# Kernel optimization log

Hardware: AMD Instinct MI355X
Metric: run time of the kernel (lower is better)

The kernel has to match this reference:

```python
"""Hybrid streaming encoder trunk (2 layers), one inference step for two request groups.

Each layer is a single adaLN-modulated mixer sub-layer with DeepNorm post-normalisation:
  shift, scale, gate = Linear(SiLU(c))
  h   = LN(x) * (1 + scale) + shift
  p   = h @ W_in  -> [pool value | pool gate | ssd z | ssd xBC | ssd dt]
  a   = PoolMixer(pool value) * SiLU(pool gate)          (2048 channels, 4 groups, windows 2/4/8/16)
  s   = GatedRMSNorm(SSD(conv(xBC), dt) + D*x, z)      (6144 channels, 96 heads, 8 B/C groups)
  x   = LN(alpha * x + gate * ([a | s] @ W_out))
Every mixer is strictly causal per frame (hence chunk-causal).

Inputs:
  x_prompt  (BATCH, SEQ, D_MODEL)          first SEQ frames of BATCH new streams (positions 0..SEQ-1)
  x_sample  (DEC_BATCH, DEC_SEQ, D_MODEL)  next frames of DEC_BATCH running streams (positions PAST_LEN..)
  state_pool (DEPTH, DEC_BATCH, 15, W_POOL)        last 15 pool-branch input rows
  state_conv (DEPTH, DEC_BATCH, 3, CONV_DIM)       last 3 pre-conv xBC rows
  state_ssm  (DEPTH, DEC_BATCH, SSD_HEADS, SSD_HEAD_DIM, SSD_STATE)  SSD recurrent state
  c_prompt (BATCH, D_MODEL), c_sample (DEC_BATCH, D_MODEL) conditioning vectors
  weights stacked over a leading DEPTH axis.
Outputs (tuple):
  y_prompt (BATCH, SEQ, D_MODEL), y_sample (DEC_BATCH, DEC_SEQ, D_MODEL),
  new_pool_prompt (DEPTH, BATCH, 15, W_POOL), new_conv_prompt (DEPTH, BATCH, 3, CONV_DIM),
  new_ssm_prompt (DEPTH, BATCH, SSD_HEADS, SSD_HEAD_DIM, SSD_STATE),
  new_pool_sample (DEPTH, DEC_BATCH, 15, W_POOL), new_conv_sample (DEPTH, DEC_BATCH, 3, CONV_DIM),
  new_ssm_sample (DEPTH, DEC_BATCH, SSD_HEADS, SSD_HEAD_DIM, SSD_STATE)
"""
import math
import jax, jax.numpy as jnp
from jax import lax

D_MODEL = 4096
BATCH = 4
SEQ = 2048
DEPTH = 2
DEC_BATCH = 16
DEC_SEQ = 32
PAST_LEN = 1024

CHUNK = 64
D_INNER = 2 * D_MODEL
W_POOL = D_INNER // 4
POOL_WINDOWS = (2, 4, 8, 16)
N_POOL_GROUPS = len(POOL_WINDOWS)
POOL_GW = W_POOL // N_POOL_GROUPS
POOL_HIST = max(POOL_WINDOWS) - 1
W_SSD = D_INNER - W_POOL
SSD_HEAD_DIM = 64
SSD_HEADS = W_SSD // SSD_HEAD_DIM
SSD_GROUPS = 8
SSD_HPG = SSD_HEADS // SSD_GROUPS
SSD_STATE = 128
CONV_W = 4
CONV_DIM = W_SSD + 2 * SSD_GROUPS * SSD_STATE
IN_DIM = 2 * W_POOL + W_SSD + CONV_DIM + SSD_HEADS
ALPHA = (2 * DEPTH) ** 0.25
BETA = (8 * DEPTH) ** -0.25
LN_EPS = 1e-5
RMS_EPS = 1e-5


def layer_norm(x):
    x32 = x.astype(jnp.float32)
    mu = jnp.mean(x32, axis=-1, keepdims=True)
    var = jnp.mean(jnp.square(x32 - mu), axis=-1, keepdims=True)
    return (x32 - mu) * lax.rsqrt(var + LN_EPS)


def pool_mixer(u, prev, start_pos, w_pool, pool_scale):
    """Multi-scale trailing mean minus token. u (b,L,W_POOL), prev (b,15,W_POOL)."""
    b, L, _ = u.shape
    full = jnp.concatenate([prev.astype(u.dtype), u], axis=1)
    new_prev = full[:, -POOL_HIST:]
    f32 = full.astype(jnp.float32).reshape(b, POOL_HIST + L, N_POOL_GROUPS, POOL_GW)
    cs = jnp.concatenate([jnp.zeros_like(f32[:, :1]), jnp.cumsum(f32, axis=1)], axis=1)
    end = cs[:, POOL_HIST + 1:]
    pos = start_pos + jnp.arange(L)
    means = []
    for g, w in enumerate(POOL_WINDOWS):
        s = end[:, :, g] - cs[:, POOL_HIST + 1 - w: POOL_HIST + 1 - w + L, g]
        cnt = jnp.minimum(pos + 1, w).astype(jnp.float32)
        means.append(s / cnt[None, :, None])
    mean = jnp.stack(means, axis=2)
    pooled = mean - f32[:, POOL_HIST:]
    out = jnp.einsum('blgc,gcd->blgd', pooled, w_pool.astype(jnp.float32)).reshape(b, L, W_POOL)
    return out * pool_scale.astype(jnp.float32), new_prev


def causal_conv(u, prev, w, bias):
    """Depthwise causal conv width CONV_W + SiLU. u (b,L,C), prev (b,CONV_W-1,C)."""
    L = u.shape[1]
    full = jnp.concatenate([prev.astype(u.dtype), u], axis=1)
    new_prev = full[:, -(CONV_W - 1):]
    f32 = full.astype(jnp.float32)
    w32 = w.astype(jnp.float32)
    out = sum(f32[:, k:k + L] * w32[k] for k in range(CONV_W)) + bias.astype(jnp.float32)
    return jax.nn.silu(out), new_prev


def ssd_scan(xh, dt, A, Bm, Cm, h0):
    """Mamba-2 SSD, exact per-token recurrence computed in blocks of CHUNK.
    xh (b,L,G,K,P), dt (b,L,G,K), A (G,K), Bm/Cm (b,L,G,N), h0 (b,G,K,P,N)."""
    b, L = xh.shape[:2]
    nc = -(-L // CHUNK)
    pad = nc * CHUNK - L
    padt = lambda t: jnp.pad(t, [(0, 0), (0, pad)] + [(0, 0)] * (t.ndim - 2))
    a = padt(dt * A)
    xdt = padt(xh * dt[..., None])
    Bp, Cp = padt(Bm), padt(Cm)
    chunk = lambda t: t.reshape((b, nc, CHUNK) + t.shape[2:])
    a, xdt, Bc, Cc = chunk(a), chunk(xdt), chunk(Bp), chunk(Cp)
    a_cs = jnp.cumsum(a, axis=2)
    seg = a_cs[:, :, :, None] - a_cs[:, :, None, :]
    tril = jnp.tril(jnp.ones((CHUNK, CHUNK), dtype=bool))[None, None, :, :, None, None]
    Lmat = jnp.exp(jnp.where(tril, seg, -jnp.inf))
    CB = jnp.einsum('bclgn,bcsgn->bclsg', Cc, Bc)
    y_diag = jnp.einsum('bclsg,bclsgk,bcsgkp->bclgkp', CB, Lmat, xdt)
    decay = jnp.exp(a_cs[:, :, -1:] - a_cs)
    states = jnp.einsum('bcsgn,bcsgk,bcsgkp->bcgkpn', Bc, decay, xdt)
    chunk_decay = jnp.exp(a_cs[:, :, -1])

    def step(h, inp):
        dec, st = inp
        return dec[..., None, None] * h + st, h

    h_final, h_prev = lax.scan(step, h0.astype(jnp.float32),
                               (jnp.moveaxis(chunk_decay, 1, 0), jnp.moveaxis(states, 1, 0)))
    h_prev = jnp.moveaxis(h_prev, 0, 1)
    y_off = jnp.einsum('bclgn,bcgkpn,bclgk->bclgkp', Cc, h_prev, jnp.exp(a_cs))
    y = (y_diag + y_off).reshape((b, nc * CHUNK) + xh.shape[2:])[:, :L]
    return y, h_final


def trunk_layer(x, c, pool_prev, conv_prev, ssm_prev, start_pos,
                w_ada, b_ada, w_in, w_pool, pool_scale, conv_w, conv_b,
                dt_bias, a_log, d_skip, ssd_norm_w, w_out, ln_g, ln_b):
    b, L, _ = x.shape
    mod = (jnp.einsum('bd,de->be', jax.nn.silu(c), w_ada) + b_ada).astype(jnp.float32)
    shift, scale, gate = jnp.split(mod, 3, axis=-1)
    h = (layer_norm(x) * (1.0 + scale[:, None]) + shift[:, None]).astype(x.dtype)
    proj = jnp.einsum('bld,de->ble', h, w_in)
    u_pool, g_pool, z, xbc, dt_raw = jnp.split(
        proj, [W_POOL, 2 * W_POOL, 2 * W_POOL + W_SSD, 2 * W_POOL + W_SSD + CONV_DIM], axis=-1)
    pool_out, new_pool = pool_mixer(u_pool, pool_prev, start_pos, w_pool, pool_scale)
    pool_out = pool_out * jax.nn.silu(g_pool.astype(jnp.float32))
    xbc_c, new_conv = causal_conv(xbc, conv_prev, conv_w, conv_b)
    xs, Bm, Cm = jnp.split(xbc_c, [W_SSD, W_SSD + SSD_GROUPS * SSD_STATE], axis=-1)
    dt = jax.nn.softplus(dt_raw.astype(jnp.float32) + dt_bias.astype(jnp.float32))
    A = -jnp.exp(a_log.astype(jnp.float32))
    xh = xs.reshape(b, L, SSD_GROUPS, SSD_HPG, SSD_HEAD_DIM)
    y, new_ssm = ssd_scan(xh, dt.reshape(b, L, SSD_GROUPS, SSD_HPG), A.reshape(SSD_GROUPS, SSD_HPG),
                          Bm.reshape(b, L, SSD_GROUPS, SSD_STATE), Cm.reshape(b, L, SSD_GROUPS, SSD_STATE),
                          ssm_prev.reshape(b, SSD_GROUPS, SSD_HPG, SSD_HEAD_DIM, SSD_STATE))
    y = y + d_skip.astype(jnp.float32).reshape(SSD_GROUPS, SSD_HPG)[:, :, None] * xh
    y = y.reshape(b, L, W_SSD) * jax.nn.silu(z.astype(jnp.float32))
    yg = y.reshape(b, L, SSD_GROUPS, W_SSD // SSD_GROUPS)
    yg = yg * lax.rsqrt(jnp.mean(jnp.square(yg), axis=-1, keepdims=True) + RMS_EPS)
    ssd_out = yg.reshape(b, L, W_SSD) * ssd_norm_w.astype(jnp.float32)
    mixed = jnp.concatenate([pool_out, ssd_out], axis=-1).astype(x.dtype)
    o = jnp.einsum('ble,ed->bld', mixed, w_out).astype(jnp.float32)
    r = ALPHA * x.astype(jnp.float32) + gate[:, None] * o
    x_new = (layer_norm(r) * ln_g.astype(jnp.float32) + ln_b.astype(jnp.float32)).astype(x.dtype)
    return x_new, new_pool, new_conv, new_ssm.reshape(b, SSD_HEADS, SSD_HEAD_DIM, SSD_STATE)


def setup_inputs(seed: int = 0) -> dict:
    key = jax.random.key(seed)
    ks = jax.random.split(key, 24)
    f32 = jnp.float32
    nrm = lambda k, s, sc: jax.random.normal(k, s, f32) * sc
    dt0 = jnp.exp(jax.random.uniform(ks[15], (DEPTH, SSD_HEADS), f32) * (math.log(0.1) - math.log(0.001))
                  + math.log(0.001))
    return {
        "x_prompt": nrm(ks[0], (BATCH, SEQ, D_MODEL), 1.0),
        "x_sample": nrm(ks[1], (DEC_BATCH, DEC_SEQ, D_MODEL), 1.0),
        "state_pool": nrm(ks[2], (DEPTH, DEC_BATCH, POOL_HIST, W_POOL), 1.0),
        "state_conv": nrm(ks[3], (DEPTH, DEC_BATCH, CONV_W - 1, CONV_DIM), 1.0),
        "state_ssm": nrm(ks[4], (DEPTH, DEC_BATCH, SSD_HEADS, SSD_HEAD_DIM, SSD_STATE), 0.1),
        "c_prompt": nrm(ks[5], (BATCH, D_MODEL), 1.0),
        "c_sample": nrm(ks[6], (DEC_BATCH, D_MODEL), 1.0),
        "w_ada": nrm(ks[7], (DEPTH, D_MODEL, 3 * D_MODEL), 0.5 * D_MODEL ** -0.5),
        "b_ada": nrm(ks[8], (DEPTH, 3 * D_MODEL), 0.01),
        "w_in": nrm(ks[9], (DEPTH, D_MODEL, IN_DIM), D_MODEL ** -0.5),
        "w_pool": nrm(ks[10], (DEPTH, N_POOL_GROUPS, POOL_GW, POOL_GW), POOL_GW ** -0.5),
        "pool_scale": 1.0 + nrm(ks[11], (DEPTH, W_POOL), 0.02),
        "conv_w": nrm(ks[12], (DEPTH, CONV_W, CONV_DIM), 0.4),
        "conv_b": nrm(ks[13], (DEPTH, CONV_DIM), 0.01),
        "dt_bias": dt0 + jnp.log(-jnp.expm1(-dt0)),
        "a_log": jnp.log(jax.random.uniform(ks[16], (DEPTH, SSD_HEADS), f32, 1.0, 16.0)),
        "d_skip": 1.0 + nrm(ks[17], (DEPTH, SSD_HEADS), 0.1),
        "ssd_norm_w": 1.0 + nrm(ks[18], (DEPTH, W_SSD), 0.02),
        "w_out": nrm(ks[19], (DEPTH, D_INNER, D_MODEL), BETA * D_INNER ** -0.5),
        "ln_g": 1.0 + nrm(ks[20], (DEPTH, D_MODEL), 0.02),
        "ln_b": nrm(ks[21], (DEPTH, D_MODEL), 0.01),
    }


def reference(x_prompt, x_sample, state_pool, state_conv, state_ssm, c_prompt, c_sample,
              w_ada, b_ada, w_in, w_pool, pool_scale, conv_w, conv_b,
              dt_bias, a_log, d_skip, ssd_norm_w, w_out, ln_g, ln_b):
    nb = x_prompt.shape[0]
    yp, ys = x_prompt, x_sample
    pp, pc, psm, sp, sc, ssm = [], [], [], [], [], []
    for l in range(DEPTH):
        params = (w_ada[l], b_ada[l], w_in[l], w_pool[l], pool_scale[l], conv_w[l], conv_b[l],
                  dt_bias[l], a_log[l], d_skip[l], ssd_norm_w[l], w_out[l], ln_g[l], ln_b[l])
        yp, a1, a2, a3 = trunk_layer(
            yp, c_prompt,
            jnp.zeros((nb, POOL_HIST, W_POOL), x_prompt.dtype),
            jnp.zeros((nb, CONV_W - 1, CONV_DIM), x_prompt.dtype),
            jnp.zeros((nb, SSD_HEADS, SSD_HEAD_DIM, SSD_STATE), jnp.float32),
            0, *params)
        ys, b1, b2, b3 = trunk_layer(ys, c_sample, state_pool[l], state_conv[l], state_ssm[l],
                                     PAST_LEN, *params)
        pp.append(a1); pc.append(a2); psm.append(a3)
        sp.append(b1); sc.append(b2); ssm.append(b3)
    return (yp, ys, jnp.stack(pp), jnp.stack(pc), jnp.stack(psm),
            jnp.stack(sp), jnp.stack(sc), jnp.stack(ssm))
```

## Files before the change

kernel.hip:

```cpp
#include <hip/hip_runtime.h>
#include <cstdio>
#include <cstdint>
namespace pg8 {
#define PG8_LAS __attribute__((address_space(3)))
typedef unsigned short bf16_t;
typedef short bf16x8 __attribute__((ext_vector_type(8)));
typedef float f32x4 __attribute__((ext_vector_type(4)));
typedef unsigned u32x4 __attribute__((ext_vector_type(4)));
constexpr int BM = 256, BK = 64, HALF = 128, HTB = HALF * BK * 2  , STAGE_BYTES = 8 * HTB, NXCD = 8, WGM = 8;

__host__ __device__ __forceinline__ int lds_byte(int r, int c) { const int st = (r >> 4) * 2 + (c >> 5), rr = r & 15, cc = c & 31, ob = rr * 64 + cc * 2; return st * 1024 + (ob ^ (((ob >> 9) & 1) << 5)); }
__host__ __device__ __forceinline__ void stage_rc(int b, int& R, int& C) { const int st = b / 1024, sb = b % 1024, swz = sb ^ (((sb >> 9) & 1) << 5); R = (st >> 1) * 16 + swz / 64; C = (st & 1) * 32 + (swz % 64) / 2; }
__host__ __device__ __forceinline__ int perm32(int rho) { const int n = rho >> 4, i = rho & 15; return 8 * (i >> 2) + 4 * n + (i & 3); }

struct Unit { int pm, pn, g; };
struct Gemm { const bf16_t* A; const bf16_t* Bt; int M, N, K, lda, ldb; size_t a_goff, b_goff; };

struct StaticOrder {
    int nM, nN, nwg, G, c;
    __host__ __device__ void init(int M, int N, int G_, int c_) { nM = M / BM; nN = N / BM; nwg = nM * nN; G = G_; c = c_; }
    __host__ __device__ bool next(int i, Unit& u) const {
        const long L = (long)i * G + c; if (L >= nwg) return false;
        int wgid = (int)L; { const int q = nwg / NXCD, r = nwg % NXCD, xcd = wgid % NXCD, off = wgid / NXCD; wgid = (xcd < r ? xcd * (q + 1) : r * (q + 1) + (xcd - r) * q) + off; }
        const int nig = WGM * nN, gid = wgid / nig, fm = gid * WGM, gsz = (nM - fm) < WGM ? (nM - fm) : WGM;
        u.pm = fm + ((wgid % nig) % gsz); u.pn = (wgid % nig) / gsz; u.g = 0; return true;
    }
    __device__ __forceinline__ void a_ready(const Unit&) const {}
    __device__ __forceinline__ void done(const Unit&) const {}
};
struct GroupOrder {
    int nM, nN, ng, G, c;
    __host__ __device__ void init(int M, int N, int ng_, int G_, int c_) { nM = M / BM; nN = N / BM; ng = ng_; G = G_; c = c_; }
    __host__ __device__ bool next(int i, Unit& u) const {
        const long L = (long)i * G + c; if (L >= (long)nM * nN * ng) return false;
        const int per = nM * nN, l = (int)L; u.g = l / per; const int r = l % per; u.pm = r % nM; u.pn = r / nM; return true;
    }
    __device__ __forceinline__ void a_ready(const Unit&) const {}
    __device__ __forceinline__ void done(const Unit&) const {}
};

__device__ __forceinline__ unsigned cvt_pk_bf16(float lo, float hi) { unsigned r; asm volatile("v_cvt_pk_bf16_f32 %0, %1, %2" : "=v"(r) : "v"(lo), "v"(hi)); return r; }
__device__ __forceinline__ float silu_f(float x) { return x * __builtin_amdgcn_rcpf(1.0f + __expf(-x)); }

struct EpiF32 {
    static constexpr bool PERM = false, AFTER_DRAIN = false;
    float* C; int ldc;
    __device__ __forceinline__ void operator()(const f32x4 (&acc)[2][2][4][2], const Unit& u, int wr, int wc, int fr, int fq) const {
        const int row0 = u.pm * BM + wr * 64 + fr, col0 = u.pn * BM + wc * 32 + 4 * fq;
#pragma unroll
        for (int ai = 0; ai < 2; ++ai)
#pragma unroll
            for (int m = 0; m < 4; ++m) { float* rowp = C + (size_t)(row0 + ai * HALF + m * 16) * ldc + col0;
#pragma unroll
                for (int bj = 0; bj < 2; ++bj)
#pragma unroll
                    for (int n = 0; n < 2; ++n) *(f32x4*)(rowp + bj * HALF + n * 16) = acc[ai][bj][m][n]; }
    }
};
struct EpiPool {
    static constexpr bool PERM = true, AFTER_DRAIN = false;
    bf16_t* O; int ldo; const float* gp; int ldp; const float* pscale;
    __device__ __forceinline__ void operator()(const f32x4 (&acc)[2][2][4][2], const Unit& u, int wr, int wc, int fr, int fq) const {
        const int row0 = u.pm * BM + wr * 64 + fr, col0 = u.g * 512 + u.pn * BM + wc * 32 + 8 * fq;
        f32x4 ps[2][2];
#pragma unroll
        for (int bj = 0; bj < 2; ++bj)
#pragma unroll
            for (int n = 0; n < 2; ++n) ps[bj][n] = *(const f32x4*)(pscale + col0 + bj * HALF + 4 * n);
#pragma unroll
        for (int ai = 0; ai < 2; ++ai)
#pragma unroll
            for (int m = 0; m < 4; ++m) { const size_t row = (size_t)(row0 + ai * HALF + m * 16);
#pragma unroll
                for (int bj = 0; bj < 2; ++bj) { const int c = col0 + bj * HALF;
                    const f32x4 g0 = *(const f32x4*)(gp + row * ldp + c), g1 = *(const f32x4*)(gp + row * ldp + c + 4);
                    f32x4 v0 = acc[ai][bj][m][0] * ps[bj][0], v1 = acc[ai][bj][m][1] * ps[bj][1];
#pragma unroll
                    for (int j = 0; j < 4; ++j) { v0[j] *= silu_f(g0[j]); v1[j] *= silu_f(g1[j]); }
                    u32x4 w; w.x = cvt_pk_bf16(v0[0], v0[1]); w.y = cvt_pk_bf16(v0[2], v0[3]); w.z = cvt_pk_bf16(v1[0], v1[1]); w.w = cvt_pk_bf16(v1[2], v1[3]);
                    *(u32x4*)(O + row * ldo + c) = w; } }
    }
};
struct EpiResid {
    static constexpr bool PERM = false, AFTER_DRAIN = false;
    float* R; int ldr; const float* xp; const float* xs; const float* gate; int ldg; float alpha;
    __device__ __forceinline__ void operator()(const f32x4 (&acc)[2][2][4][2], const Unit& u, int wr, int wc, int fr, int fq) const {
        const int row0 = u.pm * BM + wr * 64 + fr, col0 = u.pn * BM + wc * 32 + 4 * fq;
#pragma unroll
        for (int ai = 0; ai < 2; ++ai)
#pragma unroll
            for (int m = 0; m < 4; ++m) { const int row = row0 + ai * HALF + m * 16;
                const int b = row < 8192 ? (row >> 11) : 4 + ((row - 8192) >> 5);
                const float* xr = row < 8192 ? xp + (size_t)row * 4096 : xs + (size_t)(row - 8192) * 4096;
                const float* gr = gate + (size_t)b * ldg; float* rr = R + (size_t)row * ldr;
#pragma unroll
                for (int bj = 0; bj < 2; ++bj)
#pragma unroll
                    for (int n = 0; n < 2; ++n) { const int c = col0 + bj * HALF + n * 16;
                        const f32x4 xv = *(const f32x4*)(xr + c), gv = *(const f32x4*)(gr + c);
                        *(f32x4*)(rr + c) = xv * alpha + gv * acc[ai][bj][m][n]; } }
    }
};

template <class Epi, class Sched, bool ALIGN_EPI = false, bool SP2 = false>
__device__ __forceinline__ void gemm_phase(PG8_LAS unsigned char* lds, const Gemm g, const Sched& S, const Epi& E, const int tid) {
    const int wid = __builtin_amdgcn_readfirstlane(tid >> 6), lane = tid & 63, wr = wid >> 2, wc = wid & 3, fr = lane & 15, fq = lane >> 4;
    const int K = g.K, nt = K / BK;
    unsigned voffA[2], voffB[2];
#pragma unroll
    for (int i = 0; i < 2; ++i) { int R, C; stage_rc(tid * 16 + i * 8192, R, C); const int Rb = Epi::PERM ? ((R & ~31) + perm32(R & 31)) : R;
        voffA[i] = (unsigned)(R * g.lda + C) * 2u; voffB[i] = (unsigned)(Rb * g.ldb + C) * 2u; }
    const size_t kstep = (size_t)(BK * 2);
    const size_t hstepA = (size_t)HALF * g.lda * 2, hstepB = (size_t)HALF * g.ldb * 2;
    const size_t tstepA = 2 * hstepA, tstepB = 2 * hstepB;
    const unsigned ldsw = (unsigned)wid * 1024u;
    const int aoff = lds_byte(wr * 64 + fr, fq * 8), boff = lds_byte(wc * 32 + fr, fq * 8);
#define PG8_SA(b, h) (((b) * 2 + (h)) * HTB)
#define PG8_SB(b, h) ((4 + (b) * 2 + (h)) * HTB)
#define PG8_STAGE(bufoff, gbase, voff) do { _Pragma("unroll") for (int _i = 0; _i < 2; ++_i) \
        __builtin_amdgcn_global_load_lds((const unsigned*)((const char*)(gbase) + (voff)[_i]), (PG8_LAS unsigned*)(lds + (bufoff) + ldsw + _i * 8192), 16, 0, 0); } while (0)
#define PG8_LDA(dst, b, h) do { _Pragma("unroll") for (int m = 0; m < 4; ++m) _Pragma("unroll") for (int k = 0; k < 2; ++k) dst[m][k] = *(const PG8_LAS bf16x8*)(lds + PG8_SA(b, h) + aoff + m * 2048 + k * 1024); } while (0)
#define PG8_LDB(dst, b, h) do { _Pragma("unroll") for (int n = 0; n < 2; ++n) _Pragma("unroll") for (int k = 0; k < 2; ++k) dst[n][k] = *(const PG8_LAS bf16x8*)(lds + PG8_SB(b, h) + boff + n * 2048 + k * 1024); } while (0)
#define PG8_MMA(ai, bj, At, Bt) do { __builtin_amdgcn_s_setprio(1); _Pragma("unroll") for (int m = 0; m < 4; ++m) _Pragma("unroll") for (int n = 0; n < 2; ++n) _Pragma("unroll") for (int k = 0; k < 2; ++k) \
        acc[ai][bj][m][n] = __builtin_amdgcn_mfma_f32_16x16x32_bf16(Bt[n][k], At[m][k], acc[ai][bj][m][n], 0, 0, 0); __builtin_amdgcn_s_setprio(0); } while (0)
#define PG8_WAIT_V(n) asm volatile("s_waitcnt vmcnt(" #n ")" ::: "memory")
#define PG8_WAIT_L(n) asm volatile("s_waitcnt lgkmcnt(" #n ")" ::: "memory")
#define PG8_BAR __builtin_amdgcn_s_barrier()
#define PG8_SCHED __builtin_amdgcn_sched_barrier(0)
    Unit cur, nxt; int ui = 0;
    if (!S.next(0, cur)) return;
    f32x4 acc[2][2][4][2];
#pragma unroll
    for (int a = 0; a < 2; ++a)
#pragma unroll
        for (int b = 0; b < 2; ++b)
#pragma unroll
            for (int m = 0; m < 4; ++m)
#pragma unroll
                for (int n = 0; n < 2; ++n) acc[a][b][m][n] = (f32x4){0.f, 0.f, 0.f, 0.f};
    bf16x8 At[4][2], B0[2][2], B1[2][2];
    const char* cA = (const char*)g.A + (size_t)cur.g * g.a_goff * 2 + (size_t)cur.pm * tstepA; const char* cB = (const char*)g.Bt + (size_t)cur.g * g.b_goff * 2 + (size_t)cur.pn * tstepB;
    S.a_ready(cur);
    if constexpr (SP2) {
        PG8_STAGE(PG8_SB(0, 0), cB, voffB); PG8_STAGE(PG8_SB(0, 1), cB + hstepB, voffB); PG8_STAGE(PG8_SA(0, 0), cA, voffA); PG8_STAGE(PG8_SA(0, 1), cA + hstepA, voffA);
        if (wr == 1) PG8_BAR;
        PG8_WAIT_V(2); PG8_BAR;
        PG8_STAGE(PG8_SB(1, 0), cB + kstep, voffB); PG8_STAGE(PG8_SA(1, 0), cA + kstep, voffA); PG8_STAGE(PG8_SB(1, 1), cB + hstepB + kstep, voffB);
        PG8_WAIT_V(6); PG8_BAR;
    } else {
        PG8_STAGE(PG8_SB(0, 0), cB, voffB); PG8_STAGE(PG8_SA(0, 0), cA, voffA); PG8_STAGE(PG8_SB(0, 1), cB + hstepB, voffB); PG8_STAGE(PG8_SA(0, 1), cA + hstepA, voffA);
        if (wr == 1) PG8_BAR;
        PG8_WAIT_V(4); PG8_BAR;
        PG8_STAGE(PG8_SB(1, 0), cB + kstep, voffB); PG8_STAGE(PG8_SA(1, 0), cA + kstep, voffA); PG8_STAGE(PG8_SB(1, 1), cB + hstepB + kstep, voffB);
        PG8_WAIT_V(6); PG8_BAR;
    }
    for (;;) {
        const bool has_next = S.next(ui + 1, nxt);
        const char* nA = has_next ? (const char*)g.A + (size_t)nxt.g * g.a_goff * 2 + (size_t)nxt.pm * tstepA : cA; const char* nB = has_next ? (const char*)g.Bt + (size_t)nxt.g * g.b_goff * 2 + (size_t)nxt.pn * tstepB : cB;
        for (int t = 0; t < nt; t += 2) {
            const bool last = (t == nt - 2);
            const char* a1 = cA + (size_t)(t + 1) * kstep;
            const char* a2 = last ? nA : cA + (size_t)(t + 2) * kstep; const char* b2 = last ? nB : cB + (size_t)(t + 2) * kstep;
            const char* a3 = a2 + kstep; const char* b3 = b2 + kstep;
            if (last && has_next) S.a_ready(nxt);
            if constexpr (SP2) {
            PG8_LDB(B0, 0, 0); PG8_LDB(B1, 0, 1); PG8_SCHED; PG8_LDA(At, 0, 0); PG8_STAGE(PG8_SA(1, 1), a1 + hstepA, voffA);
            PG8_WAIT_V(8); PG8_WAIT_L(0); PG8_BAR; PG8_MMA(0, 0, At, B0); PG8_MMA(0, 1, At, B1); PG8_BAR; PG8_SCHED;
            PG8_LDA(At, 0, 1); PG8_STAGE(PG8_SB(0, 0), b2, voffB); PG8_STAGE(PG8_SB(0, 1), b2 + hstepB, voffB); PG8_STAGE(PG8_SA(0, 0), a2, voffA);
            PG8_WAIT_V(8); PG8_WAIT_L(0); PG8_BAR; PG8_MMA(1, 0, At, B0); PG8_MMA(1, 1, At, B1); PG8_BAR; PG8_SCHED;
            PG8_LDB(B0, 1, 0); PG8_LDB(B1, 1, 1); PG8_SCHED; PG8_LDA(At, 1, 0); PG8_STAGE(PG8_SA(0, 1), a2 + hstepA, voffA);
            PG8_WAIT_V(8); PG8_WAIT_L(0); PG8_BAR; PG8_MMA(0, 0, At, B0); PG8_MMA(0, 1, At, B1); PG8_BAR; PG8_SCHED;
            PG8_LDA(At, 1, 1); PG8_STAGE(PG8_SB(1, 0), b3, voffB); PG8_STAGE(PG8_SB(1, 1), b3 + hstepB, voffB); PG8_STAGE(PG8_SA(1, 0), a3, voffA);
            PG8_WAIT_V(8); PG8_WAIT_L(0); PG8_BAR; PG8_MMA(1, 0, At, B0); PG8_MMA(1, 1, At, B1); PG8_BAR; PG8_SCHED;
            } else {
            PG8_LDB(B0, 0, 0); PG8_SCHED; PG8_LDA(At, 0, 0); PG8_STAGE(PG8_SA(1, 1), a1 + hstepA, voffA);
            PG8_WAIT_L(8); PG8_BAR; PG8_WAIT_L(0); PG8_MMA(0, 0, At, B0); PG8_BAR; PG8_SCHED;
            PG8_LDB(B1, 0, 1); PG8_STAGE(PG8_SB(0, 0), b2, voffB);
            PG8_BAR; PG8_WAIT_L(0); PG8_MMA(0, 1, At, B1); PG8_BAR;
            PG8_LDA(At, 0, 1); PG8_STAGE(PG8_SA(0, 0), a2, voffA);
            PG8_BAR; PG8_WAIT_L(0); PG8_MMA(1, 0, At, B0); PG8_BAR; PG8_SCHED;
            PG8_STAGE(PG8_SB(0, 1), b2 + hstepB, voffB);
            PG8_WAIT_V(6); PG8_BAR; PG8_MMA(1, 1, At, B1); PG8_BAR;
            PG8_LDB(B0, 1, 0); PG8_SCHED; PG8_LDA(At, 1, 0); PG8_STAGE(PG8_SA(0, 1), a2 + hstepA, voffA);
            PG8_WAIT_L(8); PG8_BAR; PG8_WAIT_L(0); PG8_MMA(0, 0, At, B0); PG8_BAR; PG8_SCHED;
            PG8_LDB(B1, 1, 1); PG8_STAGE(PG8_SB(1, 0), b3, voffB);
            PG8_BAR; PG8_WAIT_L(0); PG8_MMA(0, 1, At, B1); PG8_BAR;
            PG8_LDA(At, 1, 1); PG8_STAGE(PG8_SA(1, 0), a3, voffA);
            PG8_BAR; PG8_WAIT_L(0); PG8_MMA(1, 0, At, B0); PG8_BAR; PG8_SCHED;
            PG8_STAGE(PG8_SB(1, 1), b3 + hstepB, voffB);
            PG8_WAIT_V(6); PG8_BAR; PG8_MMA(1, 1, At, B1); PG8_BAR;
            }
        }
        if constexpr (ALIGN_EPI) { if (wr == 0) PG8_BAR; }
        if constexpr (!Epi::AFTER_DRAIN) { E(acc, cur, wr, wc, fr, fq); S.done(cur); }
        if (!has_next) break;
#pragma unroll
        for (int a = 0; a < 2; ++a)
#pragma unroll
            for (int b = 0; b < 2; ++b)
#pragma unroll
                for (int m = 0; m < 4; ++m)
#pragma unroll
                    for (int n = 0; n < 2; ++n) acc[a][b][m][n] = (f32x4){0.f, 0.f, 0.f, 0.f};
        cur = nxt; cA = nA; cB = nB; ++ui;
        if constexpr (ALIGN_EPI) { if (wr == 1) PG8_BAR; }
    }
    PG8_WAIT_V(0);
    if constexpr (!ALIGN_EPI) { if (wr == 0) PG8_BAR; }
    PG8_BAR;
    if constexpr (Epi::AFTER_DRAIN) { E.fused(acc, cur, wr, wc, fr, fq, lds, wid, lane); S.done(cur); }
#undef PG8_SA
#undef PG8_SB
#undef PG8_STAGE
#undef PG8_LDA
#undef PG8_LDB
#undef PG8_MMA
#undef PG8_WAIT_V
#undef PG8_WAIT_L
#undef PG8_BAR
#undef PG8_SCHED
}
}

constexpr int DM = 4096, NBP = 4, SEQ = 2048, NBS = 16, DSEQ = 32, PAST = 1024;
constexpr int MP = NBP * SEQ, MS = NBS * DSEQ, M = MP + MS, NBT = NBP + NBS;
constexpr int WPOOL = 2048, WSSD = 6144, HD = 64, NH = 96, NS = 128, CONVD = 8192, IN_DIM = 18528, NPAD = 18688, DIN = 8192;
constexpr int C_U = 0, C_G = 2048, C_Z = 4096, C_X = 10240, C_B = C_X + 6144, C_C = C_B + 1024, C_DT = 18432;
constexpr float LN_EPS = 1e-5f, RMS_EPS = 1e-5f, ALPHA = 1.41421356237f;
constexpr size_t O_Y = 0, O_PP = 35651584, O_CP = 35897344, O_SP = 36093952, O_PS = 42385408, O_CS = 43368448, O_SS = 44154880, O_END = 69320704;
constexpr size_t MiB = 1u << 20;
constexpr size_t WS_CTL = 0, CTL_ZERO_BYTES = 1 * MiB, WS_MODF = 1 * MiB, WS_WIN = 4 * MiB, WIN_L = 146 * MiB, WS_WOUT = 296 * MiB, WOUT_L = 64 * MiB, WS_WP = 424 * MiB,
                 WS_H = 428 * MiB, WS_PROJ = 496 * MiB, WS_XBC = 1117 * MiB, WS_POOLED = 1253 * MiB, WS_DTV = 1287 * MiB, WS_YG = 1291 * MiB, WS_MIXED = 1495 * MiB,
                 WS_R = 1631 * MiB, WS_X1 = 1767 * MiB, WS_END = 1903 * MiB;
static_assert((size_t)NPAD * DM * 2 == WIN_L && (size_t)DM * DIN * 2 == WOUT_L && WS_PROJ + (size_t)M * NPAD * 4 <= WS_XBC, "ws map");
constexpr int CW_BAR = 4096;
constexpr int RING_BYTES = 131072, LDSCTL_OFF = RING_BYTES, MISC_OFF = LDSCTL_OFF + 320, LDS_BYTES = 155648;
constexpr int NWAVES = 8;
constexpr int NPHASE = 14;

#define GAS __attribute__((address_space(1)))
#define LAS __attribute__((address_space(3)))
typedef unsigned short bf16;
typedef unsigned v4u __attribute__((ext_vector_type(4)));
typedef unsigned v2u __attribute__((ext_vector_type(2)));
typedef float f32x4 __attribute__((ext_vector_type(4)));
typedef float f32x2 __attribute__((ext_vector_type(2)));
#define LDS_WAIT() asm volatile("s_waitcnt lgkmcnt(0)" ::: "memory")
#define VM_WAIT() asm volatile("s_waitcnt vmcnt(0)" ::: "memory")
__device__ __forceinline__ unsigned f2bf(float f) { unsigned u = __builtin_bit_cast(unsigned, f); return (u + 0x7fffu + ((u >> 16) & 1u)) >> 16; }
__device__ __forceinline__ unsigned pk2(float lo, float hi) { return f2bf(lo) | (f2bf(hi) << 16); }
__device__ __forceinline__ float bf2f(unsigned short b) { return __builtin_bit_cast(float, ((unsigned)b) << 16); }
__device__ __forceinline__ float silu(float x) { return x / (1.0f + __expf(-x)); }
__device__ __forceinline__ float wave_sum(float v) {
#pragma unroll
    for (int o = 1; o < 64; o <<= 1) v += __shfl_xor(v, o);
    return v;
}

#define XB_TMO      128
#define XB_XCNT(j)  (256  + 64 * (j))
#define XB_XSUB(j)  (1280 + 64 * (j))
#define XB_XGEN(j)  (2304 + 64 * (j))
#define XB_TOP      3328
#define XB_TOPGEN   3392
#define XCD_BAR_WORDS 3456
#define XB_SPIN_CAP (1u << 18)
__device__ __forceinline__ unsigned xb_ld(unsigned* p)              { return __hip_atomic_load(p, __ATOMIC_RELAXED, __HIP_MEMORY_SCOPE_AGENT); }
__device__ __forceinline__ unsigned xb_add(unsigned* p, unsigned v) { return __hip_atomic_fetch_add(p, v, __ATOMIC_RELAXED, __HIP_MEMORY_SCOPE_AGENT); }
__device__ __forceinline__ unsigned xb_xcc_id() { return (unsigned)__builtin_amdgcn_s_getreg((3 << 11) | 20) & 0xFu; }
#define XB_SPIN(cond, bar) do { unsigned _sp = 0; while (cond) { __builtin_amdgcn_s_sleep(1); \
    if ((++_sp & 255u) == 0u) { if (xb_ld(&(bar)[XB_TMO])) break; if (_sp > XB_SPIN_CAP) { atomicAdd(&(bar)[XB_TMO], 1u); break; } } } } while (0)
struct XcdBarrier { unsigned* bar; unsigned x; volatile LAS unsigned* st; };
__device__ __forceinline__ XcdBarrier xcd_barrier_post(unsigned* bar, volatile LAS unsigned* st) {
    XcdBarrier b; b.bar = bar; b.x = xb_xcc_id(); b.st = st;
    if (threadIdx.x == 0) (void)xb_add(&bar[XB_XCNT(b.x)], 1u);
    return b;
}
__device__ __forceinline__ void xcd_barrier_complete(unsigned* bar, unsigned x, unsigned& nloc, unsigned& nx) {
    const unsigned G = gridDim.x * gridDim.y * gridDim.z;
    unsigned sum, cnt, mine, sp = 0u;
    for (;;) {
        sum = 0u; cnt = 0u; mine = 0u;
#pragma unroll
        for (unsigned j = 0; j < 16; ++j) { const unsigned c = xb_ld(&bar[XB_XCNT(j)]); sum += c; cnt += (c > 0u) ? 1u : 0u; mine = (j == x) ? c : mine; }
        if (sum == G) break;
        __builtin_amdgcn_s_sleep(1);
        if ((++sp & 255u) == 0u) { if (xb_ld(&bar[XB_TMO])) break; if (sp > XB_SPIN_CAP) { atomicAdd(&bar[XB_TMO], 1u); break; } }
    }
    nloc = mine > 0u ? mine : 1u; nx = cnt > 0u ? cnt : 1u;
}
__device__ __forceinline__ void xcd_barrier(const XcdBarrier& b) {
    asm volatile("s_waitcnt vmcnt(0)" ::: "memory");
    __syncthreads();
    if (threadIdx.x == 0) {
        unsigned* bar = b.bar;
        __builtin_amdgcn_s_waitcnt(0);
        unsigned nloc = b.st[0], nx = b.st[1];
        if (nloc == 0u) { xcd_barrier_complete(bar, b.x, nloc, nx); b.st[0] = nloc; b.st[1] = nx; }
        const unsigned old = xb_add(&bar[XB_XSUB(b.x)], 1u);
        const unsigned gen = old / nloc;
        if (old + 1u == (gen + 1u) * nloc) {
            __builtin_amdgcn_fence(__ATOMIC_RELEASE, "agent");
            asm volatile("s_waitcnt vmcnt(0)" ::: "memory");
            const unsigned og = xb_add(&bar[XB_TOP], 1u);
            const unsigned tg = og / nx;
            if (og + 1u == (tg + 1u) * nx) xb_add(&bar[XB_TOPGEN], 1u);
            else XB_SPIN(xb_ld(&bar[XB_TOPGEN]) == tg, bar);
            __builtin_amdgcn_fence(__ATOMIC_ACQUIRE, "agent");
            xb_add(&bar[XB_XGEN(b.x)], 1u);
            asm volatile("s_waitcnt vmcnt(0)" ::: "memory");
        } else {
            XB_SPIN(xb_ld(&bar[XB_XGEN(b.x)]) == gen, bar);
            __builtin_amdgcn_fence(__ATOMIC_ACQUIRE, "agent");
            asm volatile("s_waitcnt vmcnt(0)" ::: "memory");
        }
    }
    __syncthreads();
}

struct Args { const float* in[21]; float* out; unsigned char* ws; int ph_lo, ph_hi; };

__device__ __forceinline__ void p0_transpose_item(const float* W, int N, bf16* WT, int ldt, LAS float* scr, int kb, int nb, int lane) {
    const int k0 = 64 * kb, n0 = 32 * nb;
#pragma unroll 8
    for (int i = 0; i < 32; ++i) { const int kk = 2 * i + (lane >> 5); scr[kk * 33 + (lane & 31)] = W[(size_t)(k0 + kk) * N + n0 + (lane & 31)]; }
    LDS_WAIT(); asm volatile("" ::: "memory");
    const int c = lane & 7;
#pragma unroll
    for (int j = 0; j < 4; ++j) { const int n = (lane >> 3) + 8 * j; const LAS float* s = scr + (8 * c) * 33 + n;
        v4u o; o.x = pk2(s[0 * 33], s[1 * 33]); o.y = pk2(s[2 * 33], s[3 * 33]); o.z = pk2(s[4 * 33], s[5 * 33]); o.w = pk2(s[6 * 33], s[7 * 33]);
        *(GAS v4u*)(WT + (size_t)(n0 + n) * ldt + k0 + 8 * c) = o; }
    LDS_WAIT(); asm volatile("" ::: "memory");
}
__device__ __forceinline__ void p0_mod_item(const Args& a, LAS unsigned char* lds, int item, int tid, int lane, int wave) {
    const int l = item >> 7, cb = item & 127, e0 = cb * 96;
    const float* W = a.in[7] + (size_t)l * DM * 3 * DM;
    const float* cp = a.in[5]; const float* cs = a.in[6];
    LAS float* sl = (LAS float*)(lds + wave * 8192);
    f32x2 acc[20];
#pragma unroll
    for (int b = 0; b < 20; ++b) acc[b] = (f32x2){0.f, 0.f};
    const bool act = lane < 48;
    for (int ch = 0; ch < 8; ++ch) {
        const int d0 = wave * 512 + ch * 64;
#pragma unroll
        for (int b = 0; b < 20; ++b) { const float c = b < 4 ? cp[b * DM + d0 + lane] : cs[(b - 4) * DM + d0 + lane]; sl[lane * 20 + b] = c / (1.0f + expf(-c)); }
        LDS_WAIT(); asm volatile("" ::: "memory");
        for (int r = 0; r < 64; r += 8) {
            f32x2 wv[8];
#pragma unroll
            for (int j = 0; j < 8; ++j) wv[j] = act ? *(const f32x2*)(W + (size_t)(d0 + r + j) * (3 * DM) + e0 + 2 * lane) : (f32x2){0.f, 0.f};
#pragma unroll
            for (int j = 0; j < 8; ++j) { const LAS f32x4* sp = (const LAS f32x4*)(sl + (r + j) * 20);
#pragma unroll
                for (int q = 0; q < 5; ++q) { const f32x4 s4 = sp[q];
#pragma unroll
                    for (int c = 0; c < 4; ++c) acc[q * 4 + c] += wv[j] * s4[c]; } }
        }
        LDS_WAIT(); asm volatile("" ::: "memory");
    }
    LAS float* red = (LAS float*)(lds + 65536 + wave * 7680);
    if (act) {
#pragma unroll
        for (int b = 0; b < 20; ++b) *(LAS f32x2*)(red + b * 96 + 2 * lane) = acc[b]; }
    __syncthreads();
    float* modf = (float*)(a.ws + WS_MODF);
    for (int idx = tid; idx < 20 * 96; idx += NWAVES * 64) { float s = 0.f;
#pragma unroll
        for (int w = 0; w < 8; ++w) s += ((LAS float*)(lds + 65536 + w * 7680))[idx];
        const int b = idx / 96, e = idx % 96; modf[(size_t)(l * 20 + b) * (3 * DM) + e0 + e] = s + a.in[8][(size_t)l * 3 * DM + e0 + e]; }
    __syncthreads();
}
__device__ __forceinline__ void p0_prologue(const Args& a, LAS unsigned char* lds, int G, int bid, int tid, int lane, int wave) {
    for (int it = bid; it < 256; it += G) p0_mod_item(a, lds, it, tid, lane, wave);
    LAS float* scr = (LAS float*)(lds + wave * 16384);
    const int gw = bid * NWAVES + wave, NGW = G * NWAVES;
    constexpr int I_IN = 64 * 579, I_OUT = 128 * 128, I_P = 8 * 16;
    constexpr int NITEMS = 2 * I_IN + 2 * I_OUT + 8 * I_P;
    for (int it = gw; it < NITEMS; it += NGW) {
        int r = it;
        if (r < 2 * I_IN) { const int l = r / I_IN; r -= l * I_IN; p0_transpose_item(a.in[9] + (size_t)l * DM * IN_DIM, IN_DIM, (bf16*)(a.ws + WS_WIN + l * WIN_L), DM, scr, r / 579, r % 579, lane); continue; } r -= 2 * I_IN;
        if (r < 2 * I_OUT) { const int l = r / I_OUT; r -= l * I_OUT; p0_transpose_item(a.in[18] + (size_t)l * DIN * DM, DM, (bf16*)(a.ws + WS_WOUT + l * WOUT_L), DIN, scr, r / 128, r % 128, lane); continue; } r -= 2 * I_OUT;
        { const int lg = r / I_P; r -= lg * I_P; p0_transpose_item(a.in[10] + (size_t)lg * 512 * 512, 512, (bf16*)(a.ws + WS_WP) + (size_t)lg * 512 * 512, 512, scr, r / 16, r % 16, lane); }
    }
    for (int i = bid * NWAVES * 64 + tid; i < 2 * (NPAD - IN_DIM) * (DM / 8); i += G * NWAVES * 64) { const int l = i / ((NPAD - IN_DIM) * (DM / 8)), r = i % ((NPAD - IN_DIM) * (DM / 8));
        *(GAS v4u*)((bf16*)(a.ws + WS_WIN + l * WIN_L) + (size_t)IN_DIM * DM + (size_t)r * 8) = (v4u){0u, 0u, 0u, 0u}; }
}

__device__ __forceinline__ void row_stats(const f32x4 (&v)[16], float& mean, float& rstd) {
    float s = 0.f;
#pragma unroll
    for (int j = 0; j < 16; ++j) s += (v[j].x + v[j].y) + (v[j].z + v[j].w);
    mean = wave_sum(s) * (1.f / DM); float q = 0.f;
#pragma unroll
    for (int j = 0; j < 16; ++j) { const f32x4 d = v[j] - mean; q += (d.x * d.x + d.y * d.y) + (d.z * d.z + d.w * d.w); }
    rstd = 1.f / sqrtf(wave_sum(q) * (1.f / DM) + LN_EPS);
}
__device__ __forceinline__ int batch_of(int m) { return m < MP ? (m >> 11) : NBP + ((m - MP) >> 5); }
__device__ __forceinline__ void mod_row_to_bf16(const f32x4 (&v)[16], const float* md, bf16* hrow, int lane) {
    float mean, rstd; row_stats(v, mean, rstd);
#pragma unroll
    for (int j = 0; j < 16; ++j) { const f32x4 sh = ((const f32x4*)md)[lane + 64 * j], sc = ((const f32x4*)(md + DM))[lane + 64 * j];
        const f32x4 o = (v[j] - mean) * rstd * (sc + 1.0f) + sh;
        ((GAS v2u*)hrow)[lane + 64 * j] = (v2u){pk2(o.x, o.y), pk2(o.z, o.w)}; }
}
__device__ __forceinline__ void phase_a(const Args& a, int G, int bid, int lane, int wave) {
    const int gw = bid * NWAVES + wave, NGW = G * NWAVES;
    const float* modf = (const float*)(a.ws + WS_MODF); bf16* H = (bf16*)(a.ws + WS_H);
    for (int m = gw; m < M; m += NGW) {
        const float* xr = m < MP ? a.in[0] + (size_t)m * DM : a.in[1] + (size_t)(m - MP) * DM;
        f32x4 v[16];
#pragma unroll
        for (int j = 0; j < 16; ++j) v[j] = ((const f32x4*)xr)[lane + 64 * j];
        mod_row_to_bf16(v, modf + (size_t)batch_of(m) * 3 * DM, H + (size_t)m * DM, lane);
    }
}
__device__ __forceinline__ void phase_g(const Args& a, int l, int G, int bid, int lane, int wave) {
    const int gw = bid * NWAVES + wave, NGW = G * NWAVES;
    const float* modf = (const float*)(a.ws + WS_MODF); bf16* H = (bf16*)(a.ws + WS_H);
    const float* R = (const float*)(a.ws + WS_R); float* xo = l == 0 ? (float*)(a.ws + WS_X1) : a.out + O_Y;
    const float* lg = a.in[19] + (size_t)l * DM; const float* lb = a.in[20] + (size_t)l * DM;
    for (int m = gw; m < M; m += NGW) {
        f32x4 v[16];
#pragma unroll
        for (int j = 0; j < 16; ++j) v[j] = ((const f32x4*)(R + (size_t)m * DM))[lane + 64 * j];
        float mean, rstd; row_stats(v, mean, rstd);
#pragma unroll
        for (int j = 0; j < 16; ++j) { v[j] = (v[j] - mean) * rstd * ((const f32x4*)lg)[lane + 64 * j] + ((const f32x4*)lb)[lane + 64 * j];
            ((GAS f32x4*)(xo + (size_t)m * DM))[lane + 64 * j] = v[j]; }
        if (l == 0) mod_row_to_bf16(v, modf + (size_t)(NBT + batch_of(m)) * 3 * DM, H + (size_t)m * DM, lane);
    }
}
__device__ __forceinline__ f32x4 pool_hist(const float* pc, const float* st, bool samp, int t) {
    if (t >= 0) return *(const f32x4*)(pc + (size_t)t * NPAD);
    if (samp) return *(const f32x4*)(st + (size_t)(15 + t) * WPOOL);
    return (f32x4){0.f, 0.f, 0.f, 0.f};
}
__device__ __forceinline__ void phase_c(const Args& a, int l, int G, int bid, int tid) {
    const float* proj = (const float*)(a.ws + WS_PROJ);
    for (int it = bid; it < 272 * 5; it += G) {
        const int seg = it / 5, cblk = it % 5, m0 = seg * 32;
        const bool samp = m0 >= MP; const int b = samp ? (m0 - MP) >> 5 : m0 >> 11, t0 = samp ? 0 : (m0 & 2047), L = samp ? DSEQ : SEQ;
        if (cblk == 0) {
            const int j0 = 4 * tid, w = 2 << (j0 >> 9);
            const float* pc = proj + (size_t)(m0 - t0) * NPAD + C_U + j0;
            const float* st = a.in[2] + (size_t)(l * NBS + b) * 15 * WPOOL + j0;
            bf16* po = (bf16*)(a.ws + WS_POOLED) + (size_t)m0 * WPOOL + j0;
            float* no = a.out + (samp ? O_PS : O_PP) + (size_t)(l * (samp ? NBS : NBP) + b) * 15 * WPOOL + j0;
            f32x4 S = (f32x4){0.f, 0.f, 0.f, 0.f};
            for (int i = 1; i < w; ++i) S += pool_hist(pc, st, samp, t0 - i);
            for (int r = 0; r < 32; ++r) { const int t = t0 + r; const f32x4 u = pool_hist(pc, st, samp, t); S += u;
                const int pos = (samp ? PAST : 0) + t; const float cnt = (float)(pos + 1 < w ? pos + 1 : w);
                const f32x4 p = S / cnt - u;
                *(GAS v2u*)(po + (size_t)r * WPOOL) = (v2u){pk2(p.x, p.y), pk2(p.z, p.w)};
                S -= pool_hist(pc, st, samp, t - w + 1);
                if (t >= L - 15) *(GAS f32x4*)(no + (size_t)(t - (L - 15)) * WPOOL) = u; }
        } else {
            const int j0 = (cblk - 1) * 2048 + 4 * tid;
            const float* cw = a.in[12] + (size_t)l * 4 * CONVD + j0;
            const f32x4 w0 = *(const f32x4*)cw, w1 = *(const f32x4*)(cw + CONVD), w2 = *(const f32x4*)(cw + 2 * CONVD), w3 = *(const f32x4*)(cw + 3 * CONVD), bs = *(const f32x4*)(a.in[13] + (size_t)l * CONVD + j0);
            const float* pc = proj + (size_t)m0 * NPAD + C_X + j0;
            f32x4 p3 = (f32x4){0.f, 0.f, 0.f, 0.f}, p2 = p3, p1 = p3;
            if (samp) { const float* st = a.in[3] + (size_t)(l * NBS + b) * 3 * CONVD + j0; p3 = *(const f32x4*)st; p2 = *(const f32x4*)(st + CONVD); p1 = *(const f32x4*)(st + 2 * CONVD); }
            else if (t0 != 0) { p3 = *(const f32x4*)(pc - 3 * (size_t)NPAD); p2 = *(const f32x4*)(pc - 2 * (size_t)NPAD); p1 = *(const f32x4*)(pc - (size_t)NPAD); }
            bf16* xo = (bf16*)(a.ws + WS_XBC) + (size_t)m0 * CONVD + j0;
            float* no = a.out + (samp ? O_CS : O_CP) + (size_t)(l * (samp ? NBS : NBP) + b) * 3 * CONVD + j0;
            for (int r = 0; r < 32; ++r) { const f32x4 cur = *(const f32x4*)(pc + (size_t)r * NPAD);
                f32x4 o = w0 * p3 + w1 * p2 + w2 * p1 + w3 * cur + bs;
                o.x = silu(o.x); o.y = silu(o.y); o.z = silu(o.z); o.w = silu(o.w);
                *(GAS v2u*)(xo + (size_t)r * CONVD) = (v2u){pk2(o.x, o.y), pk2(o.z, o.w)};
                const int t = t0 + r; if (t >= L - 3) *(GAS f32x4*)(no + (size_t)(t - (L - 3)) * CONVD) = cur;
                p3 = p2; p2 = p1; p1 = cur; }
        }
    }
    float* dtv = (float*)(a.ws + WS_DTV);
    for (int i = bid * NWAVES * 64 + tid; i < M * NH; i += G * NWAVES * 64) { const int m = i / NH, h = i % NH;
        const float x = proj[(size_t)m * NPAD + C_DT + h] + a.in[14][l * NH + h];
        dtv[(size_t)h * M + m] = fmaxf(x, 0.f) + log1pf(expf(-fabsf(x))); }
}
typedef short s16x4 __attribute__((ext_vector_type(4)));
typedef short s16x8 __attribute__((ext_vector_type(8)));
constexpr int SSD_STAGE = 49152, SSD_XX = 0, SSD_BS = 16384, SSD_CS = 32768, SSD_HB = 98304, SSD_TAB = 135168;
__device__ __forceinline__ unsigned off_b(unsigned row, unsigned ch) { return 256u * row + 16u * (ch ^ (((row & 3u) << 2) | ((row >> 2) & 3u))); }
__device__ __forceinline__ s16x8 tr_frag(LAS unsigned char* img, int lane, int c, int ks) {
    const unsigned g = (unsigned)lane >> 4, qq = ((unsigned)lane & 15u) >> 2, pp = (unsigned)lane & 3u;
    const unsigned a0 = off_b(32u * ks + 8u * g + qq, 2u * c + (pp >> 1)) + 8u * (pp & 1u), a1 = off_b(32u * ks + 8u * g + 4u + qq, 2u * c + (pp >> 1)) + 8u * (pp & 1u);
    const s16x4 lo = __builtin_amdgcn_ds_read_tr16_b64_v4i16((LAS s16x4*)(img + a0)), hi = __builtin_amdgcn_ds_read_tr16_b64_v4i16((LAS s16x4*)(img + a1));
    return __builtin_shufflevector(lo, hi, 0, 1, 2, 3, 4, 5, 6, 7);
}
__device__ __forceinline__ s16x8 row_frag(LAS unsigned char* img, int row, int ch) { return *(const LAS s16x8*)(img + off_b((unsigned)row, (unsigned)ch)); }
__device__ __forceinline__ float ex2(float x) { return __builtin_amdgcn_exp2f(x); }
__device__ __forceinline__ unsigned scale_pk(unsigned v, float w) { return pk2(bf2f((unsigned short)(v & 0xffffu)) * w, bf2f((unsigned short)(v >> 16)) * w); }

__device__ __forceinline__ void ssd_unit(const Args& a, LAS unsigned char* lds, int l, int unit, int tid) {
    const int lane = tid & 63, wave = __builtin_amdgcn_readfirstlane(tid >> 6), r16 = lane & 15, q = lane >> 4;
    const int lt = wave & 3, ph = wave >> 2;
    const bool samp = unit >= NBP * NH; const int u2 = samp ? unit - NBP * NH : unit; const int b = u2 / NH, h = u2 % NH, g = h / 12;
    const int nchunk = samp ? 1 : SEQ / 64, vr = samp ? DSEQ : 64, mbase = samp ? MP + b * DSEQ : b * SEQ;
    const float A2 = -expf(a.in[15][l * NH + h]) * 1.44269504089f, Dk = a.in[16][l * NH + h];
    const bf16* xbc = (const bf16*)(a.ws + WS_XBC); const float* proj = (const float*)(a.ws + WS_PROJ); const float* dtt = (const float*)(a.ws + WS_DTV) + (size_t)h * M + mbase; float* yg = (float*)(a.ws + WS_YG);
    const int xrow = tid >> 3, xch = tid & 7, brow = tid >> 4, bch = tid & 15;
    const int lrow = 16 * lt + r16;
    v4u xr, br[2], cr[2]; f32x4 zr[2]; float dtl;
    const v4u zero4 = (v4u){0u, 0u, 0u, 0u};
#define SSD_LOAD(c) do { const size_t m0_ = (size_t)mbase + 64 * (size_t)(c); \
        xr = xrow < vr ? *(const v4u*)(xbc + (m0_ + xrow) * CONVD + h * HD + 8 * xch) : zero4; \
        _Pragma("unroll") for (int i_ = 0; i_ < 2; ++i_) { const int row_ = brow + 32 * i_; const bf16* rp_ = xbc + (m0_ + row_) * CONVD + WSSD + g * NS + 8 * bch; \
            br[i_] = row_ < vr ? *(const v4u*)rp_ : zero4; cr[i_] = row_ < vr ? *(const v4u*)(rp_ + 1024) : zero4; } \
        _Pragma("unroll") for (int j_ = 0; j_ < 2; ++j_) zr[j_] = lrow < vr ? *(const f32x4*)(proj + (m0_ + lrow) * NPAD + C_Z + h * HD + 16 * (2 * ph + j_) + 4 * q) : (f32x4){0.f, 0.f, 0.f, 0.f}; \
        dtl = lane < vr ? dtt[64 * (c) + lane] : 0.f; } while (0)
#define SSD_STAGE_WRITE(i_) do { LAS float* tb_ = (LAS float*)(lds + SSD_TAB + (2 * wave + (i_)) * 1024); float cs_ = dtl * A2; \
        _Pragma("unroll") for (int o_ = 1; o_ < 64; o_ <<= 1) { const float t_ = __shfl_up(cs_, o_); cs_ += lane >= o_ ? t_ : 0.f; } \
        const float tot_ = __shfl(cs_, 63); tb_[lane] = cs_; tb_[64 + lane] = dtl; tb_[128 + lane] = dtl * ex2(tot_ - cs_); \
        LDS_WAIT(); asm volatile("" ::: "memory"); \
        LAS unsigned char* st_ = lds + (i_) * SSD_STAGE; const float w_ = tb_[128 + xrow]; \
        *(LAS v4u*)(st_ + SSD_XX + off_b(xrow, xch)) = xr; \
        *(LAS v4u*)(st_ + SSD_XX + off_b(xrow, 8 + xch)) = (v4u){scale_pk(xr.x, w_), scale_pk(xr.y, w_), scale_pk(xr.z, w_), scale_pk(xr.w, w_)}; \
        _Pragma("unroll") for (int i2_ = 0; i2_ < 2; ++i2_) { *(LAS v4u*)(st_ + SSD_BS + off_b(brow + 32 * i2_, bch)) = br[i2_]; *(LAS v4u*)(st_ + SSD_CS + off_b(brow + 32 * i2_, bch)) = cr[i2_]; } } while (0)
#define SSD_BAR() do { asm volatile("s_waitcnt lgkmcnt(0)" ::: "memory"); __builtin_amdgcn_s_barrier(); asm volatile("" ::: "memory"); } while (0)

    f32x4 Hacc[2][2];
#pragma unroll
    for (int i = 0; i < 2; ++i)
#pragma unroll
        for (int j = 0; j < 2; ++j) Hacc[i][j] = samp ? *(const f32x4*)(a.in[4] + ((size_t)((l * NBS + b) * NH + h) * HD + 16 * (2 * ph + j) + r16) * NS + 16 * (2 * lt + i) + 4 * q) : (f32x4){0.f, 0.f, 0.f, 0.f};
    SSD_LOAD(0);
    f32x4 zc[2] = {zr[0], zr[1]};
    SSD_STAGE_WRITE(0);
#define SSD_HWRITE(i_) do { LAS unsigned char* hb_ = lds + SSD_HB + (i_) * 16384; \
        _Pragma("unroll") for (int i2_ = 0; i2_ < 2; ++i2_) _Pragma("unroll") for (int j2_ = 0; j2_ < 2; ++j2_) { const f32x4 v_ = Hacc[i2_][j2_]; \
            *(LAS v2u*)(hb_ + off_b(16 * (2 * ph + j2_) + r16, 2 * (2 * lt + i2_) + (q >> 1)) + 8 * (q & 1)) = (v2u){pk2(v_.x, v_.y), pk2(v_.z, v_.w)}; } } while (0)
    SSD_HWRITE(0);
    SSD_BAR();
    for (int c = 0; c < nchunk; ++c) {
        const bool more = c + 1 < nchunk;
        if (more) SSD_LOAD(c + 1);
        LAS unsigned char* st = lds + (c & 1) * SSD_STAGE; LAS unsigned char* hb = lds + SSD_HB + (c & 1) * 16384; LAS float* tb = (LAS float*)(lds + SSD_TAB + (2 * wave + (c & 1)) * 1024);
        s16x8 cf[4];
#pragma unroll
        for (int kk = 0; kk < 4; ++kk) cf[kk] = row_frag(st + SSD_CS, lrow, 4 * kk + q);
        f32x4 acc[2] = {(f32x4){0.f, 0.f, 0.f, 0.f}, (f32x4){0.f, 0.f, 0.f, 0.f}};
#pragma unroll
        for (int j = 0; j < 2; ++j)
#pragma unroll
            for (int kk = 0; kk < 4; ++kk) acc[j] = __builtin_amdgcn_mfma_f32_16x16x32_bf16(row_frag(hb, 16 * (2 * ph + j) + r16, 4 * kk + q), cf[kk], acc[j], 0, 0, 0);
        const float acl = tb[lrow], el = ex2(acl);
        acc[0] = acc[0] * el; acc[1] = acc[1] * el;
#pragma unroll
        for (int k2 = 0; k2 < 2; ++k2) if (k2 <= (lt >> 1)) {
            f32x4 gx = (f32x4){0.f, 0.f, 0.f, 0.f}, gy = gx;
            const int sx = 32 * k2 + 8 * (r16 >> 2) + (r16 & 3);
#pragma unroll
            for (int kk = 0; kk < 4; ++kk) { gx = __builtin_amdgcn_mfma_f32_16x16x32_bf16(row_frag(st + SSD_BS, sx, 4 * kk + q), cf[kk], gx, 0, 0, 0);
                                             gy = __builtin_amdgcn_mfma_f32_16x16x32_bf16(row_frag(st + SSD_BS, sx + 4, 4 * kk + q), cf[kk], gy, 0, 0, 0); }
            const int s0 = 32 * k2 + 8 * q;
            const f32x4 as0 = *(const LAS f32x4*)(tb + s0), as1 = *(const LAS f32x4*)(tb + s0 + 4), d0 = *(const LAS f32x4*)(tb + 64 + s0), d1 = *(const LAS f32x4*)(tb + 64 + s0 + 4);
#pragma unroll
            for (int e = 0; e < 4; ++e) { gx[e] = (s0 + e <= lrow) ? gx[e] * ex2(acl - as0[e]) * d0[e] : 0.f; gy[e] = (s0 + 4 + e <= lrow) ? gy[e] * ex2(acl - as1[e]) * d1[e] : 0.f; }
            const s16x8 gms = __builtin_bit_cast(s16x8, (v4u){pk2(gx[0], gx[1]), pk2(gx[2], gx[3]), pk2(gy[0], gy[1]), pk2(gy[2], gy[3])});
#pragma unroll
            for (int j = 0; j < 2; ++j) acc[j] = __builtin_amdgcn_mfma_f32_16x16x32_bf16(tr_frag(st + SSD_XX, lane, 2 * ph + j, k2), gms, acc[j], 0, 0, 0);
        }
#pragma unroll
        for (int j = 0; j < 2; ++j) { const int p0 = 16 * (2 * ph + j) + 4 * q;
            const v2u xw = *(const LAS v2u*)(st + SSD_XX + off_b(lrow, p0 >> 3) + 2 * (p0 & 7));
            f32x4 y = acc[j] + Dk * (f32x4){bf2f((unsigned short)(xw.x & 0xffffu)), bf2f((unsigned short)(xw.x >> 16)), bf2f((unsigned short)(xw.y & 0xffffu)), bf2f((unsigned short)(xw.y >> 16))};
            y.x *= silu(zc[j].x); y.y *= silu(zc[j].y); y.z *= silu(zc[j].z); y.w *= silu(zc[j].w);
            if (lrow < vr) *(GAS f32x4*)(yg + ((size_t)mbase + 64 * c + lrow) * WSSD + h * HD + p0) = y; }
        const float cd = ex2(tb[63]);
#pragma unroll
        for (int i = 0; i < 2; ++i)
#pragma unroll
            for (int j = 0; j < 2; ++j) Hacc[i][j] = Hacc[i][j] * cd;
#pragma unroll
        for (int k2 = 0; k2 < 2; ++k2) { s16x8 bt[2], xs[2];
#pragma unroll
            for (int i = 0; i < 2; ++i) { bt[i] = tr_frag(st + SSD_BS, lane, 2 * lt + i, k2); xs[i] = tr_frag(st + SSD_XX, lane, 4 + 2 * ph + i, k2); }
#pragma unroll
            for (int i = 0; i < 2; ++i)
#pragma unroll
                for (int j = 0; j < 2; ++j) Hacc[i][j] = __builtin_amdgcn_mfma_f32_16x16x32_bf16(bt[i], xs[j], Hacc[i][j], 0, 0, 0); }
        if (more) { SSD_HWRITE((c + 1) & 1); SSD_STAGE_WRITE((c + 1) & 1); zc[0] = zr[0]; zc[1] = zr[1]; }
        SSD_BAR();
    }
    float* so = a.out + (samp ? O_SS : O_SP) + (size_t)((l * (samp ? NBS : NBP) + b) * NH + h) * HD * NS;
#pragma unroll
    for (int i = 0; i < 2; ++i)
#pragma unroll
        for (int j = 0; j < 2; ++j) *(GAS f32x4*)(so + (size_t)(16 * (2 * ph + j) + r16) * NS + 16 * (2 * lt + i) + 4 * q) = Hacc[i][j];
#undef SSD_LOAD
#undef SSD_STAGE_WRITE
#undef SSD_HWRITE
#undef SSD_BAR
}
__device__ __forceinline__ void phase_e(const Args& a, int l, int G, int bid, int lane, int wave) {
    const int gw = bid * NWAVES + wave, NGW = G * NWAVES;
    const float* yg = (const float*)(a.ws + WS_YG); bf16* mx = (bf16*)(a.ws + WS_MIXED);
    for (int it = gw; it < M * 8; it += NGW) { const int m = it >> 3, g = it & 7;
        const f32x4* yr = (const f32x4*)(yg + (size_t)m * WSSD + g * 768); f32x4 v[3]; float ss = 0.f;
#pragma unroll
        for (int j = 0; j < 3; ++j) { v[j] = yr[lane + 64 * j]; ss += (v[j].x * v[j].x + v[j].y * v[j].y) + (v[j].z * v[j].z + v[j].w * v[j].w); }
        const float rstd = 1.f / sqrtf(wave_sum(ss) * (1.f / 768.f) + RMS_EPS);
        const f32x4* nw = (const f32x4*)(a.in[17] + (size_t)l * WSSD + g * 768);
#pragma unroll
        for (int j = 0; j < 3; ++j) { const f32x4 o = v[j] * rstd * nw[lane + 64 * j];
            ((GAS v2u*)(mx + (size_t)m * DIN + WPOOL + g * 768))[lane + 64 * j] = (v2u){pk2(o.x, o.y), pk2(o.z, o.w)}; }
    }
}

__global__ void __launch_bounds__(NWAVES * 64, 2) trunk_fwd(Args args) {
    extern __shared__ __attribute__((aligned(16))) unsigned char lds_raw[];
    LAS unsigned char* lds = (LAS unsigned char*)lds_raw;
    volatile LAS unsigned* MISC = (volatile LAS unsigned*)(lds + MISC_OFF);
    const int tid = threadIdx.x, lane = tid & 63, wave = __builtin_amdgcn_readfirstlane(tid >> 6);
    const int G = gridDim.x, bid = blockIdx.x;
    unsigned* ctl = (unsigned*)(args.ws + WS_CTL);
    for (int u = tid; u < (LDS_BYTES - LDSCTL_OFF) / 4; u += NWAVES * 64) ((LAS unsigned*)(lds + LDSCTL_OFF))[u] = 0u;
    __syncthreads();
    const int lo = args.ph_lo, hi = args.ph_hi;
    XcdBarrier bar; bar.bar = ctl + CW_BAR; bar.x = 0; bar.st = MISC + 8;
    if (hi - lo > 1) bar = xcd_barrier_post(ctl + CW_BAR, MISC + 8);
#ifndef PROBE_MASK
#define PROBE_MASK 0
#endif
#define REP(kind) for (int _r = 0; _r < (((PROBE_MASK) >> (kind)) & 1 ? 2 : 1); ++_r)
#define IN(k) (lo <= (k) && (k) < hi)
#define BOTH(k) (IN(k) && IN((k) + 1))
#define SEAM(k) do { if (BOTH(k)) xcd_barrier(bar); } while (0)

    if (IN(0)) { REP(0) p0_prologue(args, lds, G, bid, tid, lane, wave); SEAM(0); }
    if (IN(1)) { REP(1) phase_a(args, G, bid, lane, wave); SEAM(1); }
    for (int l = 0; l < 2; ++l) {
        const int pb = 2 + 6 * l;
        int tl = threadIdx.x; asm volatile("" : "+v"(tl));
        const int lanel = tl & 63, wavel = __builtin_amdgcn_readfirstlane(tl >> 6);
        if (IN(pb)) {
            pg8::Gemm g{(const pg8::bf16_t*)(args.ws + WS_H), (const pg8::bf16_t*)(args.ws + WS_WIN + (size_t)l * WIN_L), M, NPAD, DM, DM, DM, 0, 0};
            pg8::StaticOrder S; S.init(M, NPAD, G, bid);
            pg8::EpiF32 E{(float*)(args.ws + WS_PROJ), NPAD};
            pg8::gemm_phase<pg8::EpiF32, pg8::StaticOrder, true, true>(lds, g, S, E, tl);
#if (PROBE_MASK >> 2) & 1
            __syncthreads(); pg8::gemm_phase<pg8::EpiF32, pg8::StaticOrder, true, true>(lds, g, S, E, tl);
#endif

            SEAM(pb);
        }
        if (IN(pb + 1)) { REP(3) phase_c(args, l, G, bid, tl); SEAM(pb + 1); }
        if (IN(pb + 2)) {
            { pg8::Gemm g{(const pg8::bf16_t*)(args.ws + WS_POOLED), (const pg8::bf16_t*)(args.ws + WS_WP) + (size_t)l * 4 * 512 * 512, M, 512, 512, WPOOL, 512, 512, (size_t)512 * 512};
              pg8::GroupOrder S; S.init(M, 512, 4, G, bid);
              pg8::EpiPool E{(pg8::bf16_t*)(args.ws + WS_MIXED), DIN, (const float*)(args.ws + WS_PROJ) + C_G, NPAD, args.in[11] + (size_t)l * WPOOL};
              pg8::gemm_phase<pg8::EpiPool, pg8::GroupOrder, true, true>(lds, g, S, E, tl);
#if (PROBE_MASK >> 4) & 1
            __syncthreads(); pg8::gemm_phase<pg8::EpiPool, pg8::GroupOrder, true, true>(lds, g, S, E, tl);
#endif
 }
            __syncthreads();
            REP(5) for (int k = 0; ; ++k) {
                int u;
                if (G == 256) { if (k >= (bid < 128 ? 2 : 13)) break; u = k == 0 ? bid : (bid < 128 ? 256 + bid : NBP * NH + (bid - 128) * 12 + (k - 1)); }
                else { u = bid + k * G; if (u >= (NBP + NBS) * NH) break; }
                ssd_unit(args, lds, l, u, tl); }
            SEAM(pb + 2);
        }
        if (IN(pb + 3)) { REP(6) phase_e(args, l, G, bid, lanel, wavel); SEAM(pb + 3); }
        if (IN(pb + 4)) {
            pg8::Gemm g{(const pg8::bf16_t*)(args.ws + WS_MIXED), (const pg8::bf16_t*)(args.ws + WS_WOUT + (size_t)l * WOUT_L), M, DM, DIN, DIN, DIN, 0, 0};
            pg8::StaticOrder S; S.init(M, DM, G, bid);
            const float* xp = l == 0 ? args.in[0] : (const float*)(args.ws + WS_X1); const float* xs = l == 0 ? args.in[1] : (const float*)(args.ws + WS_X1) + (size_t)MP * DM;
            pg8::EpiResid E{(float*)(args.ws + WS_R), DM, xp, xs, (const float*)(args.ws + WS_MODF) + (size_t)l * NBT * 3 * DM + 2 * DM, 3 * DM, ALPHA};
            pg8::gemm_phase<pg8::EpiResid, pg8::StaticOrder, true, true>(lds, g, S, E, tl);
#if (PROBE_MASK >> 7) & 1
            __syncthreads(); pg8::gemm_phase<pg8::EpiResid, pg8::StaticOrder, true, true>(lds, g, S, E, tl);
#endif

            SEAM(pb + 4);
        }
        if (IN(pb + 5)) { REP(8) phase_g(args, l, G, bid, lanel, wavel); if (pb + 5 < NPHASE - 1) SEAM(pb + 5); }
    }
#undef IN
#undef BOTH
#undef SEAM
}

#ifndef MK_SPLIT
#define MK_SPLIT 0
#endif
extern "C" void kernel_launch(void* const* d_in, const int* in_sizes, int n_in, void* d_out, int out_size, void* d_ws, size_t ws_size, hipStream_t stream) {
    static int grid = 0;
    if (grid == 0) {
        if (n_in != 21 || (size_t)out_size != O_END || ws_size < WS_END) { fprintf(stderr, "kernel_launch: unexpected shapes: n_in %d out %d ws %zu; nothing launched\n", n_in, out_size, ws_size); grid = -1; return; }
        int dev = 0, cus = 0, per_cu = 0;
        if (hipGetDevice(&dev) != hipSuccess || hipDeviceGetAttribute(&cus, hipDeviceAttributeMultiprocessorCount, dev) != hipSuccess) { grid = -1; return; }
        if (hipFuncSetAttribute((const void*)trunk_fwd, hipFuncAttributeMaxDynamicSharedMemorySize, LDS_BYTES) != hipSuccess) { fprintf(stderr, "kernel_launch: hipFuncSetAttribute failed\n"); grid = -1; return; }
        if (hipOccupancyMaxActiveBlocksPerMultiprocessor(&per_cu, (const void*)trunk_fwd, NWAVES * 64, LDS_BYTES) != hipSuccess || per_cu < 1) { fprintf(stderr, "kernel_launch: occupancy query says %d blocks per CU\n", per_cu); (void)hipGetLastError(); grid = -1; return; }
        grid = cus;
    }
    if (grid < 0) return;
    if (hipMemsetAsync((char*)d_ws + WS_CTL, 0, CTL_ZERO_BYTES, stream) != hipSuccess) return;
    Args a{};
    for (int i = 0; i < 21; ++i) a.in[i] = (const float*)d_in[i];
    a.out = (float*)d_out; a.ws = (unsigned char*)d_ws;
#if MK_SPLIT
    for (int ph = 0; ph < NPHASE; ++ph) { a.ph_lo = ph; a.ph_hi = ph + 1; hipLaunchKernelGGL(trunk_fwd, dim3(grid), dim3(NWAVES * 64), LDS_BYTES, stream, a); }
#else
    a.ph_lo = 0; a.ph_hi = NPHASE; hipLaunchKernelGGL(trunk_fwd, dim3(grid), dim3(NWAVES * 64), LDS_BYTES, stream, a);
#endif
}
```

Measured before the change: 5.350 ms.

## Fuse in-projection epilogue into bf16 splits, split-K the sample out-projection

The in-projection GEMM epilogue now writes separate bf16 buffers per consumer instead of one fp32 projection matrix. It applies SiLU to the pool gate and z, computes softplus(dt+bias) transposed, and writes the pool and conv state histories straight to the outputs. Downstream phases (pooling, conv, SSD, pool epilogue, RMS norm) read bf16 inputs, and the SSD output is stored as bf16, cutting intermediate memory traffic and removing the dt loop from phase_c. The small decode-row slice of the out-projection becomes an 8-way split-K into fp32 slabs that phase_g sums together with the residual. This should use more workgroups on that slice, at the cost of an extra reduction pass and some bf16 rounding of intermediates.

Measured after the change: 5.024 ms. 6.1% less time.

```diff
diff --git a/kernel.hip b/kernel.hip
--- a/kernel.hip
+++ b/kernel.hip
@@ -1,3 +1,6 @@
+#ifndef PROBE_MASK
+#define PROBE_MASK 0
+#endif
 #include <hip/hip_runtime.h>
 #include <cstdio>
 #include <cstdint>
@@ -42,15 +45,17 @@
 __device__ __forceinline__ unsigned cvt_pk_bf16(float lo, float hi) { unsigned r; asm volatile("v_cvt_pk_bf16_f32 %0, %1, %2" : "=v"(r) : "v"(lo), "v"(hi)); return r; }
 __device__ __forceinline__ float silu_f(float x) { return x * __builtin_amdgcn_rcpf(1.0f + __expf(-x)); }
 
-struct EpiF32 {
+__device__ __forceinline__ f32x4 bf4_to_f32(unsigned lo, unsigned hi) { return (f32x4){__builtin_bit_cast(float, lo << 16), __builtin_bit_cast(float, lo & 0xffff0000u), __builtin_bit_cast(float, hi << 16), __builtin_bit_cast(float, hi & 0xffff0000u)}; }
+struct EpiSlab {
     static constexpr bool PERM = false, AFTER_DRAIN = false;
-    float* C; int ldc;
+    float* C; int ldc; size_t gstride;
     __device__ __forceinline__ void operator()(const f32x4 (&acc)[2][2][4][2], const Unit& u, int wr, int wc, int fr, int fq) const {
-        const int row0 = u.pm * BM + wr * 64 + fr, col0 = u.pn * BM + wc * 32 + 4 * fq;
+        asm volatile("" : "+v"(fr), "+v"(fq));
+        const int row0 = u.pm * BM + wr * 64 + fr, col0 = u.pn * BM + wc * 32 + 4 * fq; float* Cg = C + (size_t)u.g * gstride;
 #pragma unroll
         for (int ai = 0; ai < 2; ++ai)
 #pragma unroll
-            for (int m = 0; m < 4; ++m) { float* rowp = C + (size_t)(row0 + ai * HALF + m * 16) * ldc + col0;
+            for (int m = 0; m < 4; ++m) { float* rowp = Cg + (size_t)(row0 + ai * HALF + m * 16) * ldc + col0;
 #pragma unroll
                 for (int bj = 0; bj < 2; ++bj)
 #pragma unroll
@@ -59,8 +64,9 @@
 };
 struct EpiPool {
     static constexpr bool PERM = true, AFTER_DRAIN = false;
-    bf16_t* O; int ldo; const float* gp; int ldp; const float* pscale;
+    bf16_t* O; int ldo; const bf16_t* sg; int ldp; const float* pscale;
     __device__ __forceinline__ void operator()(const f32x4 (&acc)[2][2][4][2], const Unit& u, int wr, int wc, int fr, int fq) const {
+        asm volatile("" : "+v"(fr), "+v"(fq));
         const int row0 = u.pm * BM + wr * 64 + fr, col0 = u.g * 512 + u.pn * BM + wc * 32 + 8 * fq;
         f32x4 ps[2][2];
 #pragma unroll
@@ -73,10 +79,8 @@
             for (int m = 0; m < 4; ++m) { const size_t row = (size_t)(row0 + ai * HALF + m * 16);
 #pragma unroll
                 for (int bj = 0; bj < 2; ++bj) { const int c = col0 + bj * HALF;
-                    const f32x4 g0 = *(const f32x4*)(gp + row * ldp + c), g1 = *(const f32x4*)(gp + row * ldp + c + 4);
-                    f32x4 v0 = acc[ai][bj][m][0] * ps[bj][0], v1 = acc[ai][bj][m][1] * ps[bj][1];
-#pragma unroll
-                    for (int j = 0; j < 4; ++j) { v0[j] *= silu_f(g0[j]); v1[j] *= silu_f(g1[j]); }
+                    const u32x4 gq = *(const u32x4*)(sg + row * ldp + c);
+                    const f32x4 v0 = acc[ai][bj][m][0] * ps[bj][0] * bf4_to_f32(gq.x, gq.y), v1 = acc[ai][bj][m][1] * ps[bj][1] * bf4_to_f32(gq.z, gq.w);
                     u32x4 w; w.x = cvt_pk_bf16(v0[0], v0[1]); w.y = cvt_pk_bf16(v0[2], v0[3]); w.z = cvt_pk_bf16(v1[0], v1[1]); w.w = cvt_pk_bf16(v1[2], v1[3]);
                     *(u32x4*)(O + row * ldo + c) = w; } }
     }
@@ -85,6 +89,7 @@
     static constexpr bool PERM = false, AFTER_DRAIN = false;
     float* R; int ldr; const float* xp; const float* xs; const float* gate; int ldg; float alpha;
     __device__ __forceinline__ void operator()(const f32x4 (&acc)[2][2][4][2], const Unit& u, int wr, int wc, int fr, int fq) const {
+        asm volatile("" : "+v"(fr), "+v"(fq));
         const int row0 = u.pm * BM + wr * 64 + fr, col0 = u.pn * BM + wc * 32 + 4 * fq;
 #pragma unroll
         for (int ai = 0; ai < 2; ++ai)
@@ -230,13 +235,71 @@
 constexpr size_t O_Y = 0, O_PP = 35651584, O_CP = 35897344, O_SP = 36093952, O_PS = 42385408, O_CS = 43368448, O_SS = 44154880, O_END = 69320704;
 constexpr size_t MiB = 1u << 20;
 constexpr size_t WS_CTL = 0, CTL_ZERO_BYTES = 1 * MiB, WS_MODF = 1 * MiB, WS_WIN = 4 * MiB, WIN_L = 146 * MiB, WS_WOUT = 296 * MiB, WOUT_L = 64 * MiB, WS_WP = 424 * MiB,
-                 WS_H = 428 * MiB, WS_PROJ = 496 * MiB, WS_XBC = 1117 * MiB, WS_POOLED = 1253 * MiB, WS_DTV = 1287 * MiB, WS_YG = 1291 * MiB, WS_MIXED = 1495 * MiB,
-                 WS_R = 1631 * MiB, WS_X1 = 1767 * MiB, WS_END = 1903 * MiB;
-static_assert((size_t)NPAD * DM * 2 == WIN_L && (size_t)DM * DIN * 2 == WOUT_L && WS_PROJ + (size_t)M * NPAD * 4 <= WS_XBC, "ws map");
+                 WS_H = 428 * MiB, WS_UP = 496 * MiB, WS_SG = 530 * MiB, WS_SZ = 564 * MiB, WS_XP = 666 * MiB, WS_XBC = 802 * MiB, WS_POOLED = 938 * MiB, WS_DTV = 972 * MiB,
+                 WS_YG = 976 * MiB, WS_MIXED = 1078 * MiB, WS_R = 1214 * MiB, WS_X1 = 1350 * MiB, WS_SLAB = 1486 * MiB, WS_END = 1550 * MiB;
+static_assert((size_t)NPAD * DM * 2 == WIN_L && (size_t)DM * DIN * 2 == WOUT_L && WS_SZ + (size_t)M * WSSD * 2 <= WS_XP && WS_XP + (size_t)M * CONVD * 2 <= WS_XBC && WS_SLAB + (size_t)8 * MS * DM * 4 <= WS_END, "ws map");
 constexpr int CW_BAR = 4096;
 constexpr int RING_BYTES = 131072, LDSCTL_OFF = RING_BYTES, MISC_OFF = LDSCTL_OFF + 320, LDS_BYTES = 155648;
 constexpr int NWAVES = 8;
 constexpr int NPHASE = 14;
+
+struct EpiProj {
+    typedef pg8::bf16_t bf16_t; typedef pg8::f32x4 f32x4; typedef pg8::u32x4 u32x4; typedef pg8::Unit Unit; static constexpr int BM = pg8::BM, HALF = pg8::HALF;
+    static constexpr bool PERM = true, AFTER_DRAIN = false;
+    unsigned char* ws; float* out; const float* dtb; int l;
+    __device__ __forceinline__ void operator()(const f32x4 (&acc)[2][2][4][2], const Unit& u, int wr, int wc, int fr, int fq) const {
+        asm volatile("" : "+v"(fr), "+v"(fq));
+        const int pn = u.pn, row0 = u.pm * BM + wr * 64 + fr, cl = wc * 32 + 8 * fq;
+        if (pn < 8 || (pn >= 40 && pn < 72)) {
+            const bool pool = pn < 8; bf16_t* O = (bf16_t*)(ws + (pool ? WS_UP : WS_XP)); const int ldo = pool ? 2048 : 8192, c0 = (pool ? pn : pn - 40) * BM + cl, hist = pool ? 15 : 3;
+#pragma unroll
+            for (int ai = 0; ai < 2; ++ai)
+#pragma unroll
+                for (int m = 0; m < 4; ++m) { const int row = row0 + ai * HALF + m * 16;
+#pragma unroll
+                    for (int bj = 0; bj < 2; ++bj) { const f32x4 v0 = acc[ai][bj][m][0], v1 = acc[ai][bj][m][1];
+                        u32x4 w; w.x = pg8::cvt_pk_bf16(v0[0], v0[1]); w.y = pg8::cvt_pk_bf16(v0[2], v0[3]); w.z = pg8::cvt_pk_bf16(v1[0], v1[1]); w.w = pg8::cvt_pk_bf16(v1[2], v1[3]);
+                        *(u32x4*)(O + (size_t)row * ldo + c0 + bj * HALF) = w; }
+                    asm volatile("" ::: "memory"); }
+            if (u.pm >= 32 || (u.pm & 7) == 7) {
+#pragma unroll
+                for (int ai = 0; ai < 2; ++ai)
+#pragma unroll
+                    for (int m = 0; m < 4; ++m) { const int row = row0 + ai * HALF + m * 16;
+                        const bool samp = row >= 8192; const int t = samp ? ((row - 8192) & 31) : (row & 2047), L = samp ? 32 : 2048, b = samp ? ((row - 8192) >> 5) : (row >> 11);
+                        if (t >= L - hist) { float* nb = out + (samp ? (pool ? O_PS : O_CS) : (pool ? O_PP : O_CP)) + ((size_t)(l * (samp ? NBS : NBP) + b) * hist + (t - (L - hist))) * ldo + c0;
+#pragma unroll
+                            for (int bj = 0; bj < 2; ++bj) { *(f32x4*)(nb + bj * HALF) = acc[ai][bj][m][0]; *(f32x4*)(nb + bj * HALF + 4) = acc[ai][bj][m][1]; } }
+                        asm volatile("" ::: "memory"); }
+            }
+        } else if (pn < 40) {
+            const bool gp = pn < 16; bf16_t* O = (bf16_t*)(ws + (gp ? WS_SG : WS_SZ)); const int ldo = gp ? 2048 : 6144, c0 = (gp ? pn - 8 : pn - 16) * BM + cl;
+#pragma unroll
+            for (int ai = 0; ai < 2; ++ai)
+#pragma unroll
+                for (int m = 0; m < 4; ++m) { const int row = row0 + ai * HALF + m * 16;
+#pragma unroll
+                    for (int bj = 0; bj < 2; ++bj) { f32x4 v0 = acc[ai][bj][m][0], v1 = acc[ai][bj][m][1];
+#pragma unroll
+                        for (int j = 0; j < 4; ++j) { v0[j] = pg8::silu_f(v0[j]); v1[j] = pg8::silu_f(v1[j]); }
+                        u32x4 w; w.x = pg8::cvt_pk_bf16(v0[0], v0[1]); w.y = pg8::cvt_pk_bf16(v0[2], v0[3]); w.z = pg8::cvt_pk_bf16(v1[0], v1[1]); w.w = pg8::cvt_pk_bf16(v1[2], v1[3]);
+                        *(u32x4*)(O + (size_t)row * ldo + c0 + bj * HALF) = w; }
+                    asm volatile("" ::: "memory"); }
+        } else {
+            if (cl < 96) {
+#pragma unroll
+                for (int n = 0; n < 2; ++n)
+#pragma unroll
+                    for (int j = 0; j < 4; ++j) { const int c = cl + 4 * n + j; const float bias = dtb[c];
+#pragma unroll
+                        for (int ai = 0; ai < 2; ++ai)
+#pragma unroll
+                            for (int m = 0; m < 4; ++m) { const float x = acc[ai][0][m][n][j] + bias;
+                                ((float*)(ws + WS_DTV))[(size_t)c * 8704 + row0 + ai * HALF + m * 16] = fmaxf(x, 0.f) + log1pf(expf(-fabsf(x))); } }
+            }
+        }
+    }
+};
 
 #define GAS __attribute__((address_space(1)))
 #define LAS __attribute__((address_space(3)))
@@ -422,8 +485,18 @@
     const float* lg = a.in[19] + (size_t)l * DM; const float* lb = a.in[20] + (size_t)l * DM;
     for (int m = gw; m < M; m += NGW) {
         f32x4 v[16];
-#pragma unroll
-        for (int j = 0; j < 16; ++j) v[j] = ((const f32x4*)(R + (size_t)m * DM))[lane + 64 * j];
+        if (m < MP) {
+#pragma unroll
+            for (int j = 0; j < 16; ++j) v[j] = ((const f32x4*)(R + (size_t)m * DM))[lane + 64 * j];
+        } else {
+            const float* xr = (l == 0 ? a.in[1] : (const float*)(a.ws + WS_X1) + (size_t)MP * DM) + (size_t)(m - MP) * DM;
+            const float* gr = modf + (size_t)(l * NBT + batch_of(m)) * 3 * DM + 2 * DM; const float* sl = (const float*)(a.ws + WS_SLAB) + (size_t)(m - MP) * DM;
+#pragma unroll
+            for (int j = 0; j < 16; ++j) { f32x4 o = ((const f32x4*)sl)[lane + 64 * j];
+#pragma unroll
+                for (int k = 1; k < 8; ++k) o += ((const f32x4*)(sl + (size_t)k * MS * DM))[lane + 64 * j];
+                v[j] = ((const f32x4*)xr)[lane + 64 * j] * ALPHA + ((const f32x4*)gr)[lane + 64 * j] * o; }
+        }
         float mean, rstd; row_stats(v, mean, rstd);
 #pragma unroll
         for (int j = 0; j < 16; ++j) { v[j] = (v[j] - mean) * rstd * ((const f32x4*)lg)[lane + 64 * j] + ((const f32x4*)lb)[lane + 64 * j];
@@ -431,52 +504,44 @@
         if (l == 0) mod_row_to_bf16(v, modf + (size_t)(NBT + batch_of(m)) * 3 * DM, H + (size_t)m * DM, lane);
     }
 }
-__device__ __forceinline__ f32x4 pool_hist(const float* pc, const float* st, bool samp, int t) {
-    if (t >= 0) return *(const f32x4*)(pc + (size_t)t * NPAD);
+__device__ __forceinline__ f32x4 ld_bf4(const bf16* p) { const v2u q = *(const v2u*)p; return (f32x4){bf2f((unsigned short)(q.x & 0xffffu)), bf2f((unsigned short)(q.x >> 16)), bf2f((unsigned short)(q.y & 0xffffu)), bf2f((unsigned short)(q.y >> 16))}; }
+__device__ __forceinline__ f32x4 pool_hist(const bf16* pc, const float* st, bool samp, int t) {
+    if (t >= 0) return ld_bf4(pc + (size_t)t * WPOOL);
     if (samp) return *(const f32x4*)(st + (size_t)(15 + t) * WPOOL);
     return (f32x4){0.f, 0.f, 0.f, 0.f};
 }
 __device__ __forceinline__ void phase_c(const Args& a, int l, int G, int bid, int tid) {
-    const float* proj = (const float*)(a.ws + WS_PROJ);
     for (int it = bid; it < 272 * 5; it += G) {
         const int seg = it / 5, cblk = it % 5, m0 = seg * 32;
-        const bool samp = m0 >= MP; const int b = samp ? (m0 - MP) >> 5 : m0 >> 11, t0 = samp ? 0 : (m0 & 2047), L = samp ? DSEQ : SEQ;
+        const bool samp = m0 >= MP; const int b = samp ? (m0 - MP) >> 5 : m0 >> 11, t0 = samp ? 0 : (m0 & 2047);
         if (cblk == 0) {
             const int j0 = 4 * tid, w = 2 << (j0 >> 9);
-            const float* pc = proj + (size_t)(m0 - t0) * NPAD + C_U + j0;
+            const bf16* pc = (const bf16*)(a.ws + WS_UP) + (size_t)(m0 - t0) * WPOOL + j0;
             const float* st = a.in[2] + (size_t)(l * NBS + b) * 15 * WPOOL + j0;
             bf16* po = (bf16*)(a.ws + WS_POOLED) + (size_t)m0 * WPOOL + j0;
-            float* no = a.out + (samp ? O_PS : O_PP) + (size_t)(l * (samp ? NBS : NBP) + b) * 15 * WPOOL + j0;
             f32x4 S = (f32x4){0.f, 0.f, 0.f, 0.f};
             for (int i = 1; i < w; ++i) S += pool_hist(pc, st, samp, t0 - i);
             for (int r = 0; r < 32; ++r) { const int t = t0 + r; const f32x4 u = pool_hist(pc, st, samp, t); S += u;
                 const int pos = (samp ? PAST : 0) + t; const float cnt = (float)(pos + 1 < w ? pos + 1 : w);
                 const f32x4 p = S / cnt - u;
                 *(GAS v2u*)(po + (size_t)r * WPOOL) = (v2u){pk2(p.x, p.y), pk2(p.z, p.w)};
-                S -= pool_hist(pc, st, samp, t - w + 1);
-                if (t >= L - 15) *(GAS f32x4*)(no + (size_t)(t - (L - 15)) * WPOOL) = u; }
+                S -= pool_hist(pc, st, samp, t - w + 1); }
         } else {
             const int j0 = (cblk - 1) * 2048 + 4 * tid;
             const float* cw = a.in[12] + (size_t)l * 4 * CONVD + j0;
             const f32x4 w0 = *(const f32x4*)cw, w1 = *(const f32x4*)(cw + CONVD), w2 = *(const f32x4*)(cw + 2 * CONVD), w3 = *(const f32x4*)(cw + 3 * CONVD), bs = *(const f32x4*)(a.in[13] + (size_t)l * CONVD + j0);
-            const float* pc = proj + (size_t)m0 * NPAD + C_X + j0;
+            const bf16* pc = (const bf16*)(a.ws + WS_XP) + (size_t)m0 * CONVD + j0;
             f32x4 p3 = (f32x4){0.f, 0.f, 0.f, 0.f}, p2 = p3, p1 = p3;
             if (samp) { const float* st = a.in[3] + (size_t)(l * NBS + b) * 3 * CONVD + j0; p3 = *(const f32x4*)st; p2 = *(const f32x4*)(st + CONVD); p1 = *(const f32x4*)(st + 2 * CONVD); }
-            else if (t0 != 0) { p3 = *(const f32x4*)(pc - 3 * (size_t)NPAD); p2 = *(const f32x4*)(pc - 2 * (size_t)NPAD); p1 = *(const f32x4*)(pc - (size_t)NPAD); }
+            else if (t0 != 0) { p3 = ld_bf4(pc - 3 * (size_t)CONVD); p2 = ld_bf4(pc - 2 * (size_t)CONVD); p1 = ld_bf4(pc - (size_t)CONVD); }
             bf16* xo = (bf16*)(a.ws + WS_XBC) + (size_t)m0 * CONVD + j0;
-            float* no = a.out + (samp ? O_CS : O_CP) + (size_t)(l * (samp ? NBS : NBP) + b) * 3 * CONVD + j0;
-            for (int r = 0; r < 32; ++r) { const f32x4 cur = *(const f32x4*)(pc + (size_t)r * NPAD);
+            for (int r = 0; r < 32; ++r) { const f32x4 cur = ld_bf4(pc + (size_t)r * CONVD);
                 f32x4 o = w0 * p3 + w1 * p2 + w2 * p1 + w3 * cur + bs;
                 o.x = silu(o.x); o.y = silu(o.y); o.z = silu(o.z); o.w = silu(o.w);
                 *(GAS v2u*)(xo + (size_t)r * CONVD) = (v2u){pk2(o.x, o.y), pk2(o.z, o.w)};
-                const int t = t0 + r; if (t >= L - 3) *(GAS f32x4*)(no + (size_t)(t - (L - 3)) * CONVD) = cur;
                 p3 = p2; p2 = p1; p1 = cur; }
         }
     }
-    float* dtv = (float*)(a.ws + WS_DTV);
-    for (int i = bid * NWAVES * 64 + tid; i < M * NH; i += G * NWAVES * 64) { const int m = i / NH, h = i % NH;
-        const float x = proj[(size_t)m * NPAD + C_DT + h] + a.in[14][l * NH + h];
-        dtv[(size_t)h * M + m] = fmaxf(x, 0.f) + log1pf(expf(-fabsf(x))); }
 }
 typedef short s16x4 __attribute__((ext_vector_type(4)));
 typedef short s16x8 __attribute__((ext_vector_type(8)));
@@ -498,16 +563,16 @@
     const bool samp = unit >= NBP * NH; const int u2 = samp ? unit - NBP * NH : unit; const int b = u2 / NH, h = u2 % NH, g = h / 12;
     const int nchunk = samp ? 1 : SEQ / 64, vr = samp ? DSEQ : 64, mbase = samp ? MP + b * DSEQ : b * SEQ;
     const float A2 = -expf(a.in[15][l * NH + h]) * 1.44269504089f, Dk = a.in[16][l * NH + h];
-    const bf16* xbc = (const bf16*)(a.ws + WS_XBC); const float* proj = (const float*)(a.ws + WS_PROJ); const float* dtt = (const float*)(a.ws + WS_DTV) + (size_t)h * M + mbase; float* yg = (float*)(a.ws + WS_YG);
+    const bf16* xbc = (const bf16*)(a.ws + WS_XBC); const bf16* sz = (const bf16*)(a.ws + WS_SZ); const float* dtt = (const float*)(a.ws + WS_DTV) + (size_t)h * M + mbase; bf16* yg = (bf16*)(a.ws + WS_YG);
     const int xrow = tid >> 3, xch = tid & 7, brow = tid >> 4, bch = tid & 15;
     const int lrow = 16 * lt + r16;
-    v4u xr, br[2], cr[2]; f32x4 zr[2]; float dtl;
+    v4u xr, br[2], cr[2]; v2u zr[2]; float dtl;
     const v4u zero4 = (v4u){0u, 0u, 0u, 0u};
 #define SSD_LOAD(c) do { const size_t m0_ = (size_t)mbase + 64 * (size_t)(c); \
         xr = xrow < vr ? *(const v4u*)(xbc + (m0_ + xrow) * CONVD + h * HD + 8 * xch) : zero4; \
         _Pragma("unroll") for (int i_ = 0; i_ < 2; ++i_) { const int row_ = brow + 32 * i_; const bf16* rp_ = xbc + (m0_ + row_) * CONVD + WSSD + g * NS + 8 * bch; \
             br[i_] = row_ < vr ? *(const v4u*)rp_ : zero4; cr[i_] = row_ < vr ? *(const v4u*)(rp_ + 1024) : zero4; } \
-        _Pragma("unroll") for (int j_ = 0; j_ < 2; ++j_) zr[j_] = lrow < vr ? *(const f32x4*)(proj + (m0_ + lrow) * NPAD + C_Z + h * HD + 16 * (2 * ph + j_) + 4 * q) : (f32x4){0.f, 0.f, 0.f, 0.f}; \
+        _Pragma("unroll") for (int j_ = 0; j_ < 2; ++j_) zr[j_] = lrow < vr ? *(const v2u*)(sz + (m0_ + lrow) * WSSD + h * HD + 16 * (2 * ph + j_) + 4 * q) : (v2u){0u, 0u}; \
         dtl = lane < vr ? dtt[64 * (c) + lane] : 0.f; } while (0)
 #define SSD_STAGE_WRITE(i_) do { LAS float* tb_ = (LAS float*)(lds + SSD_TAB + (2 * wave + (i_)) * 1024); float cs_ = dtl * A2; \
         _Pragma("unroll") for (int o_ = 1; o_ < 64; o_ <<= 1) { const float t_ = __shfl_up(cs_, o_); cs_ += lane >= o_ ? t_ : 0.f; } \
@@ -525,7 +590,7 @@
 #pragma unroll
         for (int j = 0; j < 2; ++j) Hacc[i][j] = samp ? *(const f32x4*)(a.in[4] + ((size_t)((l * NBS + b) * NH + h) * HD + 16 * (2 * ph + j) + r16) * NS + 16 * (2 * lt + i) + 4 * q) : (f32x4){0.f, 0.f, 0.f, 0.f};
     SSD_LOAD(0);
-    f32x4 zc[2] = {zr[0], zr[1]};
+    v2u zc[2] = {zr[0], zr[1]};
     SSD_STAGE_WRITE(0);
 #define SSD_HWRITE(i_) do { LAS unsigned char* hb_ = lds + SSD_HB + (i_) * 16384; \
         _Pragma("unroll") for (int i2_ = 0; i2_ < 2; ++i2_) _Pragma("unroll") for (int j2_ = 0; j2_ < 2; ++j2_) { const f32x4 v_ = Hacc[i2_][j2_]; \
@@ -565,8 +630,8 @@
         for (int j = 0; j < 2; ++j) { const int p0 = 16 * (2 * ph + j) + 4 * q;
             const v2u xw = *(const LAS v2u*)(st + SSD_XX + off_b(lrow, p0 >> 3) + 2 * (p0 & 7));
             f32x4 y = acc[j] + Dk * (f32x4){bf2f((unsigned short)(xw.x & 0xffffu)), bf2f((unsigned short)(xw.x >> 16)), bf2f((unsigned short)(xw.y & 0xffffu)), bf2f((unsigned short)(xw.y >> 16))};
-            y.x *= silu(zc[j].x); y.y *= silu(zc[j].y); y.z *= silu(zc[j].z); y.w *= silu(zc[j].w);
-            if (lrow < vr) *(GAS f32x4*)(yg + ((size_t)mbase + 64 * c + lrow) * WSSD + h * HD + p0) = y; }
+            y = y * (f32x4){bf2f((unsigned short)(zc[j].x & 0xffffu)), bf2f((unsigned short)(zc[j].x >> 16)), bf2f((unsigned short)(zc[j].y & 0xffffu)), bf2f((unsigned short)(zc[j].y >> 16))};
+            if (lrow < vr) *(GAS v2u*)(yg + ((size_t)mbase + 64 * c + lrow) * WSSD + h * HD + p0) = (v2u){pk2(y.x, y.y), pk2(y.z, y.w)}; }
         const float cd = ex2(tb[63]);
 #pragma unroll
         for (int i = 0; i < 2; ++i)
@@ -595,11 +660,11 @@
 }
 __device__ __forceinline__ void phase_e(const Args& a, int l, int G, int bid, int lane, int wave) {
     const int gw = bid * NWAVES + wave, NGW = G * NWAVES;
-    const float* yg = (const float*)(a.ws + WS_YG); bf16* mx = (bf16*)(a.ws + WS_MIXED);
+    const bf16* yg = (const bf16*)(a.ws + WS_YG); bf16* mx = (bf16*)(a.ws + WS_MIXED);
     for (int it = gw; it < M * 8; it += NGW) { const int m = it >> 3, g = it & 7;
-        const f32x4* yr = (const f32x4*)(yg + (size_t)m * WSSD + g * 768); f32x4 v[3]; float ss = 0.f;
-#pragma unroll
-        for (int j = 0; j < 3; ++j) { v[j] = yr[lane + 64 * j]; ss += (v[j].x * v[j].x + v[j].y * v[j].y) + (v[j].z * v[j].z + v[j].w * v[j].w); }
+        const bf16* yr = yg + (size_t)m * WSSD + g * 768; f32x4 v[3]; float ss = 0.f;
+#pragma unroll
+        for (int j = 0; j < 3; ++j) { v[j] = ld_bf4(yr + 4 * (lane + 64 * j)); ss += (v[j].x * v[j].x + v[j].y * v[j].y) + (v[j].z * v[j].z + v[j].w * v[j].w); }
         const float rstd = 1.f / sqrtf(wave_sum(ss) * (1.f / 768.f) + RMS_EPS);
         const f32x4* nw = (const f32x4*)(a.in[17] + (size_t)l * WSSD + g * 768);
 #pragma unroll
@@ -637,19 +702,18 @@
         if (IN(pb)) {
             pg8::Gemm g{(const pg8::bf16_t*)(args.ws + WS_H), (const pg8::bf16_t*)(args.ws + WS_WIN + (size_t)l * WIN_L), M, NPAD, DM, DM, DM, 0, 0};
             pg8::StaticOrder S; S.init(M, NPAD, G, bid);
-            pg8::EpiF32 E{(float*)(args.ws + WS_PROJ), NPAD};
-            pg8::gemm_phase<pg8::EpiF32, pg8::StaticOrder, true, true>(lds, g, S, E, tl);
+            EpiProj E{args.ws, args.out, args.in[14] + (size_t)l * NH, l};
+            pg8::gemm_phase<EpiProj, pg8::StaticOrder, true, true>(lds, g, S, E, tl);
 #if (PROBE_MASK >> 2) & 1
-            __syncthreads(); pg8::gemm_phase<pg8::EpiF32, pg8::StaticOrder, true, true>(lds, g, S, E, tl);
+            __syncthreads(); pg8::gemm_phase<EpiProj, pg8::StaticOrder, true, true>(lds, g, S, E, tl);
 #endif
-
             SEAM(pb);
         }
         if (IN(pb + 1)) { REP(3) phase_c(args, l, G, bid, tl); SEAM(pb + 1); }
         if (IN(pb + 2)) {
             { pg8::Gemm g{(const pg8::bf16_t*)(args.ws + WS_POOLED), (const pg8::bf16_t*)(args.ws + WS_WP) + (size_t)l * 4 * 512 * 512, M, 512, 512, WPOOL, 512, 512, (size_t)512 * 512};
               pg8::GroupOrder S; S.init(M, 512, 4, G, bid);
-              pg8::EpiPool E{(pg8::bf16_t*)(args.ws + WS_MIXED), DIN, (const float*)(args.ws + WS_PROJ) + C_G, NPAD, args.in[11] + (size_t)l * WPOOL};
+              pg8::EpiPool E{(pg8::bf16_t*)(args.ws + WS_MIXED), DIN, (const pg8::bf16_t*)(args.ws + WS_SG), WPOOL, args.in[11] + (size_t)l * WPOOL};
               pg8::gemm_phase<pg8::EpiPool, pg8::GroupOrder, true, true>(lds, g, S, E, tl);
 #if (PROBE_MASK >> 4) & 1
             __syncthreads(); pg8::gemm_phase<pg8::EpiPool, pg8::GroupOrder, true, true>(lds, g, S, E, tl);
@@ -665,15 +729,20 @@
         }
         if (IN(pb + 3)) { REP(6) phase_e(args, l, G, bid, lanel, wavel); SEAM(pb + 3); }
         if (IN(pb + 4)) {
-            pg8::Gemm g{(const pg8::bf16_t*)(args.ws + WS_MIXED), (const pg8::bf16_t*)(args.ws + WS_WOUT + (size_t)l * WOUT_L), M, DM, DIN, DIN, DIN, 0, 0};
-            pg8::StaticOrder S; S.init(M, DM, G, bid);
-            const float* xp = l == 0 ? args.in[0] : (const float*)(args.ws + WS_X1); const float* xs = l == 0 ? args.in[1] : (const float*)(args.ws + WS_X1) + (size_t)MP * DM;
-            pg8::EpiResid E{(float*)(args.ws + WS_R), DM, xp, xs, (const float*)(args.ws + WS_MODF) + (size_t)l * NBT * 3 * DM + 2 * DM, 3 * DM, ALPHA};
-            pg8::gemm_phase<pg8::EpiResid, pg8::StaticOrder, true, true>(lds, g, S, E, tl);
+            { pg8::Gemm g{(const pg8::bf16_t*)(args.ws + WS_MIXED), (const pg8::bf16_t*)(args.ws + WS_WOUT + (size_t)l * WOUT_L), MP, DM, DIN, DIN, DIN, 0, 0};
+              pg8::StaticOrder S; S.init(MP, DM, G, bid);
+              const float* xp = l == 0 ? args.in[0] : (const float*)(args.ws + WS_X1); const float* xs = l == 0 ? args.in[1] : (const float*)(args.ws + WS_X1) + (size_t)MP * DM;
+              pg8::EpiResid E{(float*)(args.ws + WS_R), DM, xp, xs, (const float*)(args.ws + WS_MODF) + (size_t)l * NBT * 3 * DM + 2 * DM, 3 * DM, ALPHA};
+              pg8::gemm_phase<pg8::EpiResid, pg8::StaticOrder, true, true>(lds, g, S, E, tl);
 #if (PROBE_MASK >> 7) & 1
-            __syncthreads(); pg8::gemm_phase<pg8::EpiResid, pg8::StaticOrder, true, true>(lds, g, S, E, tl);
+              __syncthreads(); pg8::gemm_phase<pg8::EpiResid, pg8::StaticOrder, true, true>(lds, g, S, E, tl);
 #endif
-
+            }
+            __syncthreads();
+            { pg8::Gemm g{(const pg8::bf16_t*)(args.ws + WS_MIXED) + (size_t)MP * DIN, (const pg8::bf16_t*)(args.ws + WS_WOUT + (size_t)l * WOUT_L), MS, DM, DIN / 8, DIN, DIN, (size_t)(DIN / 8), (size_t)(DIN / 8)};
+              pg8::GroupOrder S; S.init(MS, DM, 8, G, bid);
+              pg8::EpiSlab E{(float*)(args.ws + WS_SLAB), DM, (size_t)MS * DM};
+              pg8::gemm_phase<pg8::EpiSlab, pg8::GroupOrder, true, true>(lds, g, S, E, tl); }
             SEAM(pb + 4);
         }
         if (IN(pb + 5)) { REP(8) phase_g(args, l, G, bid, lanel, wavel); if (pb + 5 < NPHASE - 1) SEAM(pb + 5); }
```
